# Kernel optimization log

Measured on AMD Instinct MI355X. Metric: run time of the kernel, lower is better.

## Reference

```python
"""Hybrid diffusion / flow-matching backbone: one inference step serving two request groups with shared weights.

Group (i), context pass: x_prompt (BATCH, SEQ, D_MODEL) runs through the context path of DEPTH layers (modulated by c_ctx, context reads only context).
Group (ii), denoising step: x_sample (DEC_BATCH, DEC_SEQ, D_MODEL) latent grid tokens (row = t // GRID_W, col = t % GRID_W),
conditioned by c (DEC_BATCH, D_MODEL), reading cached context tensors of PAST_LEN tokens in every attention layer.

Layer pattern: even layers = chunked spatial-gating MLP (A) || order-2 Hyena long convolution (B) as parallel head groups
(one combined input projection, one output projection); odd layers = multi-head latent attention (C) with QK-norm,
decoupled rotary key with 2-D axial rotary on latent tokens; every layer followed by a gated ConvFFN. All sub-layers use
pre-RMSNorm + adaLN (shift, scale, gate) from SiLU(cond) through a per-layer linear map.

Inputs: cache_ckv (DEC_BATCH, N_ODD, PAST_LEN, KV_RANK), cache_krope (DEC_BATCH, N_ODD, PAST_LEN, ROPE_DIM).
Returns the tuple (y_prompt, y_sample, new_cache_ckv, new_cache_krope):
  y_prompt        (BATCH, SEQ, D_MODEL)
  y_sample        (DEC_BATCH, DEC_SEQ, D_MODEL)
  new_cache_ckv   (BATCH, N_ODD, SEQ, KV_RANK)    normalised compressed KV latent of context tokens, per attention layer
  new_cache_krope (BATCH, N_ODD, SEQ, ROPE_DIM)   decoupled (unrotated) rotary key of context tokens, per attention layer
"""
import math
import jax, jax.numpy as jnp
from jax import lax

D_MODEL = 1024
BATCH = 32
SEQ = 256
DEPTH = 4
DEC_BATCH = 8
DEC_SEQ = 4096
PAST_LEN = 256

GRID_W = 64
N_EVEN = (DEPTH + 1) // 2
N_ODD = DEPTH // 2
A_WIDTH = D_MODEL // 2
A_GROUPS = 4
A_CH = A_WIDTH // A_GROUPS
CHUNK = 128
B_WIDTH = D_MODEL // 2
HYENA_ORDER = 2
FILTER_BANDS = 16
FILTER_EMB = 2 * FILTER_BANDS + 1
FILTER_HIDDEN = 64
IN_EVEN = 2 * A_WIDTH + (HYENA_ORDER + 1) * B_WIDTH
MIX_EVEN = A_WIDTH + B_WIDTH
MLA_HEADS = 8
Q_RANK = D_MODEL // 2
KV_RANK = D_MODEL // 4
NOPE_DIM = 128
ROPE_DIM = 64
V_DIM = 128
QK_DIM = NOPE_DIM + ROPE_DIM
ROPE_BASE = 10000.0
Q_BLOCK = 128
D_FF = ((8 * D_MODEL // 3 + 127) // 128) * 128
EPS = 1e-6


def rmsnorm(x, g):
    xf = x.astype(jnp.float32)
    y = xf * lax.rsqrt(jnp.mean(xf * xf, axis=-1, keepdims=True) + EPS)
    return (y * g.astype(jnp.float32)).astype(x.dtype)


def dwconv3(x, w, b):
    xp = jnp.pad(x, ((0, 0), (1, 1), (0, 0)))
    return xp[:, :-2] * w[0] + xp[:, 1:-1] * w[1] + xp[:, 2:] * w[2] + b


def adaln(cond, w, b):
    m = jax.nn.silu(cond) @ w + b
    return jnp.split(m[:, None, :], 6, axis=-1)


def axial_rope(x, seq_len):
    rows = seq_len // GRID_W
    row = jnp.repeat(jnp.arange(rows), GRID_W)
    col = jnp.tile(jnp.arange(GRID_W), rows)
    half = ROPE_DIM // 2
    inv = 1.0 / (ROPE_BASE ** (jnp.arange(0, half, 2, dtype=jnp.float32) / half))

    def rot(xa, pos):
        ang = pos.astype(jnp.float32)[:, None] * inv[None]
        cos = jnp.cos(ang)[None, :, None, :]
        sin = jnp.sin(ang)[None, :, None, :]
        x1, x2 = jnp.split(xa.astype(jnp.float32), 2, axis=-1)
        return jnp.concatenate([x1 * cos - x2 * sin, x2 * cos + x1 * sin], axis=-1)

    xr, xc = jnp.split(x, 2, axis=-1)
    return jnp.concatenate([rot(xr, row), rot(xc, col)], axis=-1).astype(x.dtype)


def rope_heads(x, seq_len):
    return jnp.concatenate([x[..., :NOPE_DIM], axial_rope(x[..., NOPE_DIM:], seq_len)], axis=-1)


def hyena_filters(L, w1, b1, w2, b2, w3, freq, decay):
    f32 = jnp.float32
    t = jnp.arange(L, dtype=f32)
    tn = t / L
    bands = jnp.arange(1, FILTER_BANDS + 1, dtype=f32)
    ang = (2.0 * math.pi) * tn[:, None] * bands[None]
    z = jnp.concatenate([tn[:, None], jnp.sin(ang), jnp.cos(ang)], axis=-1)
    fr = freq.astype(f32)
    h = jnp.sin(fr * (z @ w1.astype(f32) + b1.astype(f32)))
    h = jnp.sin(fr * (h @ w2.astype(f32) + b2.astype(f32)))
    h = (h @ w3.astype(f32)).reshape(L, HYENA_ORDER, B_WIDTH)
    dist = jnp.abs(t - L // 2) / L
    h = h * jnp.exp(-jnp.abs(decay.astype(f32))[None] * dist[:, None, None])
    return h / (jnp.sum(jnp.abs(h), axis=0, keepdims=True) + EPS)


def long_conv(u, h, d):
    L = u.shape[1]
    n = 2 * L
    y = jnp.fft.irfft(jnp.fft.rfft(u, n=n, axis=1) * jnp.fft.rfft(h, n=n, axis=0)[None], n=n, axis=1)
    return y[:, L // 2: L // 2 + L] + u * d.astype(jnp.float32)


def even_mixer(h, P, i):
    B, L, _ = h.shape
    p = h @ P['mix_w_in'][i]
    u, v = jnp.split(jax.nn.gelu(p[..., :2 * A_WIDTH]), 2, axis=-1)
    v = v.reshape(B, L // CHUNK, CHUNK, A_GROUPS, A_CH)
    s = jnp.einsum('gpq,bnqgc->bnpgc', P['sgu_w'][i], v) + P['sgu_b'][i].T[None, None, :, :, None]
    a_out = u * s.reshape(B, L, A_WIDTH)
    xb = dwconv3(p[..., 2 * A_WIDTH:], P['hy_conv_w'][i], P['hy_conv_b'][i]).astype(jnp.float32)
    vb, x1, x2 = jnp.split(xb, 3, axis=-1)
    filt = hyena_filters(L, P['hy_f_w1'][i], P['hy_f_b1'][i], P['hy_f_w2'][i], P['hy_f_b2'][i],
                         P['hy_f_w3'][i], P['hy_f_freq'][i], P['hy_decay'][i])
    d = P['hy_d'][i]
    z = x1 * long_conv(vb, filt[:, 0], d[0])
    z = x2 * long_conv(z, filt[:, 1], d[1])
    return jnp.concatenate([a_out, z.astype(h.dtype)], axis=-1) @ P['mix_w_out'][i]


def mla_queries(h, P, j):
    B, L, _ = h.shape
    q = (rmsnorm(h @ P['mla_w_dq'][j], P['mla_q_norm'][j]) @ P['mla_w_uq'][j]).reshape(B, L, MLA_HEADS, QK_DIM)
    return rmsnorm(q, P['mla_q_head_norm'][j])


def mla_compress(h, P, j):
    dkv = h @ P['mla_w_dkv'][j]
    return rmsnorm(dkv[..., :KV_RANK], P['mla_kv_norm'][j]), dkv[..., KV_RANK:]


def mla_expand(ckv, krope, P, j):
    B, L, _ = ckv.shape
    kv = (ckv @ P['mla_w_ukv'][j]).reshape(B, L, MLA_HEADS, NOPE_DIM + V_DIM)
    k = jnp.concatenate([kv[..., :NOPE_DIM],
                         jnp.broadcast_to(krope[:, :, None, :], (B, L, MLA_HEADS, ROPE_DIM))], axis=-1)
    return rmsnorm(k, P['mla_k_head_norm'][j]), kv[..., NOPE_DIM:]


def block_attention(q, k, v):
    B, Lq, H, Dk = q.shape
    nb = Lq // Q_BLOCK
    scale = 1.0 / math.sqrt(Dk)
    qb = q.reshape(B, nb, Q_BLOCK, H, Dk).transpose(1, 0, 2, 3, 4)

    def one(qblk):
        s = jnp.einsum('bqhd,bkhd->bhqk', qblk, k).astype(jnp.float32) * scale
        pr = jax.nn.softmax(s, axis=-1)
        return jnp.einsum('bhqk,bkhd->bqhd', pr.astype(v.dtype), v)

    out = lax.map(one, qb)
    return out.transpose(1, 0, 2, 3, 4).reshape(B, Lq, H * v.shape[-1])


def conv_ffn(h, P, l):
    up = dwconv3(h @ P['ffn_w_up'][l], P['ffn_conv_w'][l], P['ffn_conv_b'][l])
    g, u = jnp.split(up, 2, axis=-1)
    return (jax.nn.silu(g) * u) @ P['ffn_w_down'][l]


def trunk(x, cond, P, ctx_cache):
    B, L, _ = x.shape
    latent = ctx_cache is not None
    new_ckv = []
    new_kr = []
    for l in range(DEPTH):
        sh1, sc1, g1, sh2, sc2, g2 = adaln(cond, P['ada_w'][l], P['ada_b'][l])
        h = rmsnorm(x, P['norm_g'][l, 0]) * (1.0 + sc1) + sh1
        if l % 2 == 0:
            out = even_mixer(h, P, l // 2)
        else:
            j = l // 2
            q = mla_queries(h, P, j)
            ckv, kr = mla_compress(h, P, j)
            k, v = mla_expand(ckv, kr, P, j)
            if latent:
                q = rope_heads(q, L)
                k = rope_heads(k, L)
                kc, vc = mla_expand(ctx_cache[0][:, j], ctx_cache[1][:, j], P, j)
                k = jnp.concatenate([k, kc], axis=1)
                v = jnp.concatenate([v, vc], axis=1)
            else:
                new_ckv.append(ckv)
                new_kr.append(kr)
            out = block_attention(q, k, v) @ P['mla_w_o'][j]
        x = x + g1 * out
        h = rmsnorm(x, P['norm_g'][l, 1]) * (1.0 + sc2) + sh2
        x = x + g2 * conv_ffn(h, P, l)
    return x, new_ckv, new_kr


def setup_inputs(seed: int = 0) -> dict:
    key = jax.random.key(seed)
    ks = iter(jax.random.split(key, 64))

    def nrm(shape, scale):
        return jax.random.normal(next(ks), shape, jnp.float32) * scale

    def gain(shape):
        return 1.0 + nrm(shape, 0.05)

    D = D_MODEL
    return {
        'x_prompt': nrm((BATCH, SEQ, D), 1.0),
        'x_sample': nrm((DEC_BATCH, DEC_SEQ, D), 1.0),
        'cache_ckv': nrm((DEC_BATCH, N_ODD, PAST_LEN, KV_RANK), 1.0),
        'cache_krope': nrm((DEC_BATCH, N_ODD, PAST_LEN, ROPE_DIM), 1.0),
        'c': nrm((DEC_BATCH, D), 1.0),
        'c_ctx': nrm((D,), 1.0),
        'ada_w': nrm((DEPTH, D, 6 * D), 0.5 * D ** -0.5),
        'ada_b': nrm((DEPTH, 6 * D), 0.02),
        'norm_g': gain((DEPTH, 2, D)),
        'mix_w_in': nrm((N_EVEN, D, IN_EVEN), D ** -0.5),
        'sgu_w': nrm((N_EVEN, A_GROUPS, CHUNK, CHUNK), CHUNK ** -0.5),
        'sgu_b': nrm((N_EVEN, A_GROUPS, CHUNK), 0.02),
        'hy_conv_w': nrm((N_EVEN, 3, (HYENA_ORDER + 1) * B_WIDTH), 3 ** -0.5),
        'hy_conv_b': nrm((N_EVEN, (HYENA_ORDER + 1) * B_WIDTH), 0.02),
        'hy_f_w1': nrm((N_EVEN, FILTER_EMB, FILTER_HIDDEN), FILTER_EMB ** -0.5),
        'hy_f_b1': nrm((N_EVEN, FILTER_HIDDEN), 0.02),
        'hy_f_w2': nrm((N_EVEN, FILTER_HIDDEN, FILTER_HIDDEN), FILTER_HIDDEN ** -0.5),
        'hy_f_b2': nrm((N_EVEN, FILTER_HIDDEN), 0.02),
        'hy_f_w3': nrm((N_EVEN, FILTER_HIDDEN, HYENA_ORDER * B_WIDTH), FILTER_HIDDEN ** -0.5),
        'hy_f_freq': 1.0 + nrm((N_EVEN, FILTER_HIDDEN), 0.1),
        'hy_decay': jax.random.uniform(next(ks), (N_EVEN, HYENA_ORDER, B_WIDTH), jnp.float32, 3.0, 15.0),
        'hy_d': nrm((N_EVEN, HYENA_ORDER, B_WIDTH), 0.1),
        'mix_w_out': nrm((N_EVEN, MIX_EVEN, D), MIX_EVEN ** -0.5),
        'mla_w_dq': nrm((N_ODD, D, Q_RANK), D ** -0.5),
        'mla_q_norm': gain((N_ODD, Q_RANK)),
        'mla_w_uq': nrm((N_ODD, Q_RANK, MLA_HEADS * QK_DIM), Q_RANK ** -0.5),
        'mla_w_dkv': nrm((N_ODD, D, KV_RANK + ROPE_DIM), D ** -0.5),
        'mla_kv_norm': gain((N_ODD, KV_RANK)),
        'mla_w_ukv': nrm((N_ODD, KV_RANK, MLA_HEADS * (NOPE_DIM + V_DIM)), KV_RANK ** -0.5),
        'mla_q_head_norm': gain((N_ODD, QK_DIM)),
        'mla_k_head_norm': gain((N_ODD, QK_DIM)),
        'mla_w_o': nrm((N_ODD, MLA_HEADS * V_DIM, D), (MLA_HEADS * V_DIM) ** -0.5),
        'ffn_w_up': nrm((DEPTH, D, 2 * D_FF), D ** -0.5),
        'ffn_conv_w': nrm((DEPTH, 3, 2 * D_FF), 3 ** -0.5),
        'ffn_conv_b': nrm((DEPTH, 2 * D_FF), 0.02),
        'ffn_w_down': nrm((DEPTH, D_FF, D), D_FF ** -0.5),
    }


def reference(x_prompt, x_sample, cache_ckv, cache_krope, c, c_ctx,
              ada_w, ada_b, norm_g,
              mix_w_in, sgu_w, sgu_b, hy_conv_w, hy_conv_b,
              hy_f_w1, hy_f_b1, hy_f_w2, hy_f_b2, hy_f_w3, hy_f_freq, hy_decay, hy_d, mix_w_out,
              mla_w_dq, mla_q_norm, mla_w_uq, mla_w_dkv, mla_kv_norm, mla_w_ukv,
              mla_q_head_norm, mla_k_head_norm, mla_w_o,
              ffn_w_up, ffn_conv_w, ffn_conv_b, ffn_w_down):
    P = {
        'ada_w': ada_w, 'ada_b': ada_b, 'norm_g': norm_g,
        'mix_w_in': mix_w_in, 'sgu_w': sgu_w, 'sgu_b': sgu_b,
        'hy_conv_w': hy_conv_w, 'hy_conv_b': hy_conv_b,
        'hy_f_w1': hy_f_w1, 'hy_f_b1': hy_f_b1, 'hy_f_w2': hy_f_w2, 'hy_f_b2': hy_f_b2,
        'hy_f_w3': hy_f_w3, 'hy_f_freq': hy_f_freq, 'hy_decay': hy_decay, 'hy_d': hy_d,
        'mix_w_out': mix_w_out,
        'mla_w_dq': mla_w_dq, 'mla_q_norm': mla_q_norm, 'mla_w_uq': mla_w_uq,
        'mla_w_dkv': mla_w_dkv, 'mla_kv_norm': mla_kv_norm, 'mla_w_ukv': mla_w_ukv,
        'mla_q_head_norm': mla_q_head_norm, 'mla_k_head_norm': mla_k_head_norm, 'mla_w_o': mla_w_o,
        'ffn_w_up': ffn_w_up, 'ffn_conv_w': ffn_conv_w, 'ffn_conv_b': ffn_conv_b, 'ffn_w_down': ffn_w_down,
    }
    y_prompt, ckv_list, kr_list = trunk(x_prompt, c_ctx[None, :], P, None)
    new_cache_ckv = jnp.stack(ckv_list, axis=1)
    new_cache_krope = jnp.stack(kr_list, axis=1)
    y_sample, _, _ = trunk(x_sample, c, P, (cache_ckv, cache_krope))
    return (y_prompt, y_sample, new_cache_ckv, new_cache_krope)
```

## Files before the change

### kernel.hip

```cpp
#include <hip/hip_runtime.h>
#include <hip/hip_cooperative_groups.h>
#include <cstdio>
namespace cg = cooperative_groups;

typedef unsigned short u16;
using bf16x8 = __attribute__((ext_vector_type(8))) short;
using f32x4 = __attribute__((ext_vector_type(4))) float;
using f32x16 = __attribute__((ext_vector_type(16))) float;
#define DI __device__ __forceinline__

constexpr int T = 40960;
constexpr int TP = 8192;
constexpr int TK = 43008;
constexpr float EPS = 1e-6f;
constexpr size_t LDS_BYTES = 139264;

constexpr size_t OFF_WMIXIN = 0;
constexpr size_t OFF_WMIXOUT = OFF_WMIXIN + (size_t)2 * 2560 * 1024 * 2;
constexpr size_t OFF_WDQKV = OFF_WMIXOUT + (size_t)2 * 1024 * 1024 * 2;
constexpr size_t OFF_WUQ = OFF_WDQKV + (size_t)2 * 1024 * 1024 * 2;
constexpr size_t OFF_WUKV = OFF_WUQ + (size_t)2 * 1536 * 512 * 2;
constexpr size_t OFF_WO = OFF_WUKV + (size_t)2 * 2048 * 256 * 2;
constexpr size_t OFF_WSGU = OFF_WO + (size_t)2 * 1024 * 1024 * 2;
constexpr size_t OFF_WUP = OFF_WSGU + (size_t)2 * 4 * 128 * 128 * 2;
constexpr size_t OFF_WDOWN = OFF_WUP + (size_t)5632 * 1024 * 2;
constexpr size_t OFF_MOD = OFF_WDOWN + (size_t)1024 * 2816 * 2;
constexpr size_t OFF_FILT = OFF_MOD + (size_t)4 * 9 * 6144 * 4;
constexpr size_t OFF_H2 = OFF_FILT + (size_t)2 * 2 * 512 * 4352 * 2;
constexpr size_t OFF_EDGE = OFF_H2 + (size_t)2 * 4352 * 64 * 4;
constexpr size_t OFF_KR = OFF_EDGE + (size_t)640 * 4 * 5632 * 2;
constexpr size_t OFF_A = OFF_KR + (size_t)TK * 64 * 2;
constexpr size_t OFF_B = OFF_A + (size_t)T * 1024 * 2;
constexpr size_t OFF_BAR = OFF_B + (size_t)346030080;
constexpr size_t WS_NEED = OFF_BAR + 256;
constexpr size_t A_H = 0, A_Z1 = 0, A_Z2 = (size_t)T * 512 * 2, A_QN = 0, A_CKV = (size_t)T * 512 * 2, A_O = 0;
constexpr size_t B_VT = 0, B_PRT = (size_t)T * 512 * 2, B_MIX = B_PRT + (size_t)T * 1536 * 2;
constexpr size_t B_DQKV = 0, B_Q = 0, B_K = (size_t)T * 1536 * 2, B_V = B_K + (size_t)TK * 1536 * 2;
constexpr size_t B_ACT = 0;
constexpr size_t VT_SAMPLE_OFF = (size_t)32 * 8 * 128 * 256;

struct Params {
  const float* in[36];
  float* out;
  char* ws;
};


constexpr int PARM_OFF = 138240;
struct PV {
  char* smem;
  DI unsigned long long ld(int k) const {
    int off = PARM_OFF + 8 * k;
    asm volatile("" : "+v"(off));
    const unsigned long long v = *(const unsigned long long*)(smem + off);
    const unsigned lo = __builtin_amdgcn_readfirstlane((unsigned)v), hi = __builtin_amdgcn_readfirstlane((unsigned)(v >> 32));
    return ((unsigned long long)hi << 32) | lo;
  }
  DI const float* in(int k) const { return (const float*)(const __attribute__((address_space(1))) float*)ld(k); }
  DI float* out() const { return (float*)(__attribute__((address_space(1))) float*)ld(36); }
  DI char* ws() const { return (char*)(__attribute__((address_space(1))) char*)ld(37); }
};

DI int TIDX() { int t = (int)__builtin_amdgcn_workitem_id_x(); asm volatile("" : "+v"(t)); return t; }
DI u16 f2bf(float x) { unsigned u = __float_as_uint(x); u += 0x7fffu + ((u >> 16) & 1u); return (u16)(u >> 16); }
DI float bf2f(u16 h) { return __uint_as_float(((unsigned)h) << 16); }
DI unsigned pack2(float a, float b) { unsigned r; asm("v_cvt_pk_bf16_f32 %0, %1, %2" : "=v"(r) : "v"(a), "v"(b)); return r; }
DI uint2 pack4(float a, float b, float c, float d) { uint2 r; r.x = pack2(a, b); r.y = pack2(c, d); return r; }
DI float lo16(unsigned w) { return __uint_as_float(w << 16); }
DI float hi16(unsigned w) { return __uint_as_float(w & 0xffff0000u); }
DI float gelu_tanh(float x) { const float y = x * (1.f + 0.044715f * x * x); return x * __builtin_amdgcn_rcpf(1.f + __builtin_amdgcn_exp2f(-2.302208198f * y)); }
DI float silu(float x) { return x * __builtin_amdgcn_rcpf(1.f + __builtin_amdgcn_exp2f(-1.4426950409f * x)); }
DI int condrow(int m) { return m < TP ? 0 : 1 + ((m - TP) >> 12); }
template <int MASK> DI float shx(float v, int lane) {
  if (MASK == 32) return __int_as_float(__builtin_amdgcn_ds_bpermute((lane ^ 32) << 2, __float_as_int(v)));
  return __int_as_float(__builtin_amdgcn_ds_swizzle(__float_as_int(v), (MASK << 10) | 0x1f));
}
DI float wave_sum(float v, int lane) {
  v += shx<32>(v, lane); v += shx<16>(v, lane); v += shx<8>(v, lane);
  v += shx<4>(v, lane); v += shx<2>(v, lane); v += shx<1>(v, lane); return v;
}
DI int opaque_i(int x) { asm volatile("" : "+s"(x)); return x; }
DI int first_unit(int base) { const int G = opaque_i((int)gridDim.x); int r = (int)blockIdx.x - (base % G); if (r < 0) r += G; return r; }
DI const float* xin_row(const PV& p, int l, int m) {
  if (l == 0) return m < TP ? p.in(0) + (size_t)m * 1024 : p.in(1) + (size_t)(m - TP) * 1024;
  return p.out() + (size_t)m * 1024;
}


DI void grid_barrier(unsigned* bar, unsigned& bar_no) {
  asm volatile("s_waitcnt vmcnt(0)" ::: "memory");
  __syncthreads();
  ++bar_no;
  if (TIDX() == 0) {
    __builtin_amdgcn_fence(__ATOMIC_RELEASE, "agent");
    asm volatile("s_waitcnt vmcnt(0)" ::: "memory");
    const unsigned target = bar_no * gridDim.x;
    __hip_atomic_fetch_add(bar, 1u, __ATOMIC_RELAXED, __HIP_MEMORY_SCOPE_AGENT);
    while (__hip_atomic_load(bar, __ATOMIC_RELAXED, __HIP_MEMORY_SCOPE_AGENT) < target) __builtin_amdgcn_s_sleep(1);
    __builtin_amdgcn_fence(__ATOMIC_ACQUIRE, "agent");
    asm volatile("s_waitcnt vmcnt(0)" ::: "memory");
  }
  __syncthreads();
}

template <int MODE>
DI int rowmap(int n, int row0) {
  if (MODE == 0) return n + row0;
  return n < 2816 ? (n >> 7) * 256 + (n & 127) : ((n - 2816) >> 7) * 256 + 128 + ((n - 2816) & 127);
}
template <int MODE>
DI void convT(const float* __restrict__ src, u16* __restrict__ dst, int K, int N, int row0, char* smem, int& base) {
  u16* tl = (u16*)smem;
  const int tid = TIDX();
  const int nN = N >> 6, nunits = (K >> 6) * nN;
  for (int u = first_unit(base); u < nunits; u += gridDim.x) {
    const int k0 = (u / nN) << 6, n0 = (u % nN) << 6;
#pragma unroll
    for (int i = 0; i < 2; ++i) {
      const int r = (tid >> 4) + 32 * i, c4 = (tid & 15) * 4;
      const float4 v = *(const float4*)(src + (size_t)(k0 + r) * N + n0 + c4);
      tl[(c4 + 0) * 72 + r] = f2bf(v.x); tl[(c4 + 1) * 72 + r] = f2bf(v.y);
      tl[(c4 + 2) * 72 + r] = f2bf(v.z); tl[(c4 + 3) * 72 + r] = f2bf(v.w);
    }
    __syncthreads();
    {
      const int n = tid >> 3, kc = (tid & 7) * 8;
      const uint4 v = *(const uint4*)(tl + n * 72 + kc);
      *(uint4*)(dst + (size_t)rowmap<MODE>(n0 + n, row0) * K + k0 + kc) = v;
    }
    __syncthreads();
  }
  base += nunits;
}

DI void convert_ffn_weights(const PV& p, int l, char* smem, int& base) {
  convT<1>(p.in(32) + (size_t)l * 1024 * 5632, (u16*)(p.ws() + OFF_WUP), 1024, 5632, 0, smem, base);
  convT<0>(p.in(35) + (size_t)l * 2816 * 1024, (u16*)(p.ws() + OFF_WDOWN), 2816, 1024, 0, smem, base);
}

DI void phase_prep(const PV& p, char* smem) {
  const int tid = TIDX();
  int base = 0;
  char* ws = p.ws();
  for (int i = 0; i < 2; ++i) {
    convT<0>(p.in(9) + (size_t)i * 1024 * 2560, (u16*)(ws + OFF_WMIXIN) + (size_t)i * 2560 * 1024, 1024, 2560, 0, smem, base);
    convT<0>(p.in(22) + (size_t)i * 1024 * 1024, (u16*)(ws + OFF_WMIXOUT) + (size_t)i * 1024 * 1024, 1024, 1024, 0, smem, base);
    convT<0>(p.in(23) + (size_t)i * 1024 * 512, (u16*)(ws + OFF_WDQKV) + (size_t)i * 1024 * 1024, 1024, 512, 0, smem, base);
    convT<0>(p.in(26) + (size_t)i * 1024 * 320, (u16*)(ws + OFF_WDQKV) + (size_t)i * 1024 * 1024, 1024, 320, 512, smem, base);
    convT<0>(p.in(25) + (size_t)i * 512 * 1536, (u16*)(ws + OFF_WUQ) + (size_t)i * 1536 * 512, 512, 1536, 0, smem, base);
    convT<0>(p.in(28) + (size_t)i * 256 * 2048, (u16*)(ws + OFF_WUKV) + (size_t)i * 2048 * 256, 256, 2048, 0, smem, base);
    convT<0>(p.in(31) + (size_t)i * 1024 * 1024, (u16*)(ws + OFF_WO) + (size_t)i * 1024 * 1024, 1024, 1024, 0, smem, base);
  }
  convert_ffn_weights(p, 0, smem, base);
  {
    const long gtid = (long)blockIdx.x * blockDim.x + tid, gsz = (long)gridDim.x * blockDim.x;
    for (long i = gtid; i < 2 * 192 * 1024; i += gsz) {
      const int j = (int)(i / (192 * 1024)), r = (int)(i % (192 * 1024));
      ((u16*)(ws + OFF_WDQKV))[(size_t)j * 1024 * 1024 + (size_t)832 * 1024 + r] = 0;
    }
    for (long i = gtid; i < 2 * 4 * 128 * 128; i += gsz) ((u16*)(ws + OFF_WSGU))[i] = f2bf(p.in(10)[i]);
  }
  {
    float* sc = (float*)smem;
    float* part = sc + 9 * 1024;
    __syncthreads();
    for (int i = tid; i < 9 * 1024; i += 512) {
      const int r = i >> 10, k = i & 1023;
      const float c = r == 0 ? p.in(5)[k] : p.in(4)[(r - 1) * 1024 + k];
      sc[i] = silu(c);
    }
    __syncthreads();
    float* MOD = (float*)(ws + OFF_MOD);
    const int nunits = 4 * 96;
    for (int u = first_unit(base); u < nunits; u += gridDim.x) {
      const int l = u / 96, n0 = (u % 96) * 64;
      const int col = n0 + (tid & 63), kg = tid >> 6;
      float acc[9];
#pragma unroll
      for (int r = 0; r < 9; ++r) acc[r] = 0.f;
      const float* w = p.in(6) + (size_t)l * 1024 * 6144 + col;
#pragma unroll 4
      for (int k = kg * 128; k < kg * 128 + 128; ++k) {
        const float wv = w[(size_t)k * 6144];
#pragma unroll
        for (int r = 0; r < 9; ++r) acc[r] += sc[r * 1024 + k] * wv;
      }
#pragma unroll
      for (int r = 0; r < 9; ++r) part[(kg * 9 + r) * 64 + (tid & 63)] = acc[r];
      __syncthreads();
      for (int i = tid; i < 576; i += 512) {
        const int r = i >> 6, cc = i & 63;
        float s = p.in(7)[l * 6144 + n0 + cc];
#pragma unroll
        for (int g = 0; g < 8; ++g) s += part[(g * 9 + r) * 64 + cc];
        MOD[(size_t)(l * 9 + r) * 6144 + n0 + cc] = s;
      }
      __syncthreads();
    }
    base += nunits;
  }
  {
    float* zf = (float*)smem;
    float* h1 = zf + 8 * 36;
    float* H2 = (float*)(ws + OFF_H2);
    const int nunits = 2 * 544;
    for (int u = first_unit(base); u < nunits; u += gridDim.x) {
      const int i = u / 544, tg0 = (u % 544) * 8;
      __syncthreads();
      if (tid < 8 * 33) {
        const int tt = tid / 33, e = tid % 33;
        const int tg = tg0 + tt;
        const float L = tg < 256 ? 256.f : 4096.f;
        const float t = tg < 256 ? (float)tg : (float)(tg - 256);
        const float tn = t / L;
        float v;
        if (e == 0) v = tn;
        else if (e <= 16) v = sinf((6.283185307179586f * tn) * (float)e);
        else v = cosf((6.283185307179586f * tn) * (float)(e - 16));
        zf[tt * 36 + e] = v;
      }
      __syncthreads();
      const int tt = tid >> 6, jj = tid & 63;
      const float fr = p.in(19)[i * 64 + jj];
      {
        float a = p.in(15)[i * 64 + jj];
        const float* w1 = p.in(14) + (size_t)i * 33 * 64 + jj;
        for (int e = 0; e < 33; ++e) a += zf[tt * 36 + e] * w1[e * 64];
        h1[tt * 64 + jj] = sinf(fr * a);
      }
      __syncthreads();
      {
        float a = p.in(17)[i * 64 + jj];
        const float* w2 = p.in(16) + (size_t)i * 64 * 64 + jj;
        for (int e = 0; e < 64; ++e) a += h1[tt * 64 + e] * w2[e * 64];
        H2[((size_t)i * 4352 + tg0 + tt) * 64 + jj] = sinf(fr * a);
      }
    }
    base += nunits;
    __syncthreads();
  }
}

DI void phase_filters(const PV& p, char* smem) {
  const int tid = TIDX();
  float* w3s = (float*)smem;
  float* red = w3s + 512;
  float* nrm = red + 512;
  float* hbuf = nrm + 8;
  const float* H2 = (const float*)(p.ws() + OFF_H2);
  u16* FILT = (u16*)(p.ws() + OFF_FILT);
  for (int u = blockIdx.x; u < 512; u += gridDim.x) {
    const int kind = (u >> 7) & 1, i = u >> 8, cg8 = (u & 127) * 8;
    const int L = kind ? 4096 : 256, tbase = kind ? 256 : 0;
    __syncthreads();
    { const int j = tid >> 3, cc = tid & 7; w3s[j * 8 + cc] = p.in(18)[((size_t)i * 64 + j) * 1024 + cg8 + cc]; }
    __syncthreads();
    const int cc = tid & 7, tq = tid >> 3;
    const int col = cg8 + cc, o = col >> 9, c = col & 511;
    const float dec = fabsf(p.in(20)[(i * 2 + o) * 512 + c]);
    float asum = 0.f;
    for (int t = tq; t < L; t += 64) {
      const float4* hr = (const float4*)(H2 + ((size_t)i * 4352 + tbase + t) * 64);
      float a = 0.f;
#pragma unroll
      for (int j4 = 0; j4 < 16; ++j4) {
        const float4 hv = hr[j4];
        a += hv.x * w3s[(j4 * 4 + 0) * 8 + cc]; a += hv.y * w3s[(j4 * 4 + 1) * 8 + cc];
        a += hv.z * w3s[(j4 * 4 + 2) * 8 + cc]; a += hv.w * w3s[(j4 * 4 + 3) * 8 + cc];
      }
      const float dist = fabsf((float)(t - L / 2)) / (float)L;
      a *= expf(-dec * dist);
      hbuf[cc * L + t] = a;
      asum += fabsf(a);
    }
    red[tid] = asum;
    __syncthreads();
    if (tid < 8) { float s = 0.f; for (int q = 0; q < 64; ++q) s += red[q * 8 + tid]; nrm[tid] = 1.f / (s + EPS); }
    __syncthreads();
    for (int idx = tid; idx < 8 * L; idx += 512) {
      const int c2 = idx / L, t = idx - c2 * L;
      const int col2 = cg8 + c2, o2 = col2 >> 9, cch = col2 & 511;
      FILT[((size_t)(i * 2 + o2) * 512 + cch) * 4352 + tbase + t] = f2bf(hbuf[c2 * L + t] * nrm[c2]);
    }
  }
  __syncthreads();
}

DI void phase_norm(const PV& p, int l, int part, int lx) {
  const int tid_ = TIDX(); const int lane = tid_ & 63, wid = tid_ >> 6;
  const float* MOD = (const float*)(p.ws() + OFF_MOD);
  const float* g = p.in(8) + (size_t)(l * 2 + part) * 1024;
  u16* H = (u16*)(p.ws() + OFF_A + A_H);
  for (int row = blockIdx.x * 8 + wid; row < T; row += gridDim.x * 8) {
    const float* xr = xin_row(p, lx, row);
    float4 v[4];
    float ss = 0.f;
#pragma unroll
    for (int i = 0; i < 4; ++i) {
      v[i] = *(const float4*)(xr + (i * 64 + lane) * 4);
      ss += v[i].x * v[i].x + v[i].y * v[i].y + v[i].z * v[i].z + v[i].w * v[i].w;
    }
    ss = wave_sum(ss, lane);
    const float r = rsqrtf(ss * (1.f / 1024.f) + EPS);
    const float* mr = MOD + (size_t)(l * 9 + condrow(row)) * 6144 + part * 3072;
#pragma unroll
    for (int i = 0; i < 4; ++i) {
      const int k = (i * 64 + lane) * 4;
      const float4 gv = *(const float4*)(g + k), sh = *(const float4*)(mr + k), sc = *(const float4*)(mr + 1024 + k);
      const float a = v[i].x * r * gv.x * (1.f + sc.x) + sh.x;
      const float b = v[i].y * r * gv.y * (1.f + sc.y) + sh.y;
      const float c = v[i].z * r * gv.z * (1.f + sc.z) + sh.z;
      const float d = v[i].w * r * gv.w * (1.f + sc.w) + sh.w;
      *(uint2*)(H + (size_t)row * 1024 + k) = pack4(a, b, c, d);
    }
  }
}

template <bool SWAP, class Epi, class Pre>
DI void gemm_tile(const u16* A, int lda, const u16* Bt, int ldb, int K, int m0, int n0, char* smem, Epi epi, Pre pre) {
  const int tid = TIDX(), lane = tid & 63, wid = tid >> 6;
  const int wm = wid >> 1, wn = wid & 1, fr = lane & 15, fq = lane >> 4;
  const int lrow = tid >> 3, kc = tid & 7;
  const u16* ga = A + (size_t)(m0 + lrow) * lda + kc * 8;
  const u16* gb = Bt + (size_t)(n0 + lrow) * ldb + kc * 8;
  const int soff = lrow * 128 + ((kc ^ (lrow & 7)) << 4);
  uint4 ra[4], rb[2];
  f32x4 acc[4][4];
#pragma unroll
  for (int i = 0; i < 4; ++i)
#pragma unroll
    for (int j = 0; j < 4; ++j) acc[i][j] = f32x4{0.f, 0.f, 0.f, 0.f};
  const int nk = K >> 6;
#pragma unroll
  for (int i = 0; i < 4; ++i) ra[i] = *(const uint4*)(ga + (size_t)(64 * i) * lda);
#pragma unroll
  for (int i = 0; i < 2; ++i) rb[i] = *(const uint4*)(gb + (size_t)(64 * i) * ldb);
#pragma unroll
  for (int i = 0; i < 4; ++i) *(uint4*)(smem + soff + i * 8192) = ra[i];
#pragma unroll
  for (int i = 0; i < 2; ++i) *(uint4*)(smem + 32768 + soff + i * 8192) = rb[i];
  __syncthreads();
  for (int kt = 0; kt < nk; ++kt) {
    const bool more = kt + 1 < nk;
    if (more) {
      const int k0 = (kt + 1) << 6;
#pragma unroll
      for (int i = 0; i < 4; ++i) ra[i] = *(const uint4*)(ga + (size_t)(64 * i) * lda + k0);
#pragma unroll
      for (int i = 0; i < 2; ++i) rb[i] = *(const uint4*)(gb + (size_t)(64 * i) * ldb + k0);
    }
    const char* sa = smem + (kt & 1) * 49152;
    const char* sb = sa + 32768;
#pragma unroll
    for (int ks = 0; ks < 2; ++ks) {
      bf16x8 af[4], bfv[4];
      const int co = ((ks * 4 + fq) ^ (fr & 7)) << 4;
#pragma unroll
      for (int mi = 0; mi < 4; ++mi) af[mi] = *(const bf16x8*)(sa + (wm * 64 + mi * 16 + fr) * 128 + co);
#pragma unroll
      for (int ni = 0; ni < 4; ++ni) bfv[ni] = *(const bf16x8*)(sb + (wn * 64 + ni * 16 + fr) * 128 + co);
#pragma unroll
      for (int mi = 0; mi < 4; ++mi)
#pragma unroll
        for (int ni = 0; ni < 4; ++ni)
          acc[mi][ni] = SWAP ? __builtin_amdgcn_mfma_f32_16x16x32_bf16(bfv[ni], af[mi], acc[mi][ni], 0, 0, 0)
                             : __builtin_amdgcn_mfma_f32_16x16x32_bf16(af[mi], bfv[ni], acc[mi][ni], 0, 0, 0);
    }
    if (more) {
      char* da = smem + ((kt + 1) & 1) * 49152;
#pragma unroll
      for (int i = 0; i < 4; ++i) *(uint4*)(da + soff + i * 8192) = ra[i];
#pragma unroll
      for (int i = 0; i < 2; ++i) *(uint4*)(da + 32768 + soff + i * 8192) = rb[i];
    }
    __syncthreads();
  }
  uint2 pv[4][4];
#pragma unroll
  for (int mi = 0; mi < 4; ++mi)
#pragma unroll
    for (int ni = 0; ni < 4; ++ni) {
      if (SWAP) pv[mi][ni] = pre(m0 + wm * 64 + mi * 16 + fr, n0 + wn * 64 + ni * 16 + fq * 4);
      else pv[mi][ni] = pre(m0 + wm * 64 + mi * 16 + fq * 4, n0 + wn * 64 + ni * 16 + fr);
    }
#pragma unroll
  for (int mi = 0; mi < 4; ++mi)
#pragma unroll
    for (int ni = 0; ni < 4; ++ni) {
      if (SWAP) epi(m0 + wm * 64 + mi * 16 + fr, n0 + wn * 64 + ni * 16 + fq * 4, acc[mi][ni], pv[mi][ni]);
      else epi(m0 + wm * 64 + mi * 16 + fq * 4, n0 + wn * 64 + ni * 16 + fr, acc[mi][ni], pv[mi][ni]);
    }
}

template <class F>
DI void for_tiles(int nM, int nN, int sm, int sn, F f) {
  if (gridDim.x == 256) {
    const int xcd = blockIdx.x & 7, slot = blockIdx.x >> 3;
    const int am = slot % sm, bn = slot / sm;
    const int nSN = (nN + sn - 1) / sn, nS = (nM / sm) * nSN;
    for (int st = xcd; st < nS; st += 8) {
      const int tm = (st / nSN) * sm + am, tn = (st % nSN) * sn + bn;
      if (tn < nN) f(tm, tn);
    }
  } else {
    for (int t = blockIdx.x; t < nM * nN; t += gridDim.x) f(t / nN, t % nN);
  }
}


#define LAS __attribute__((address_space(3)))
constexpr int G8_HTB = 128 * 64 * 2;
DI int g8_lds_byte(int r, int c) { const int st = (r >> 4) * 2 + (c >> 5), rr = r & 15, cc = c & 31, ob = rr * 64 + cc * 2; return st * 1024 + (ob ^ (((ob >> 9) & 1) << 5)); }
DI void g8_stage_rc(int b, int& R, int& C) { const int st = b / 1024, sb = b % 1024, swz = sb ^ (((sb >> 9) & 1) << 5); R = (st >> 1) * 16 + swz / 64; C = (st & 1) * 32 + (swz % 64) / 2; }
template <int NM, int NN, int NN1, int SM1, int SN1, int SM2, int SN2>
struct TileSched {
  static constexpr int nSN1 = NN1 / SN1, nS1 = (NM / SM1) * nSN1, nSN2 = (NN - NN1) / SN2, nS2 = (NM / SM2) * nSN2, nT = NM * NN;
  int c;
  DI void init() { c = blockIdx.x; }
  DI bool next(int i, int& pm, int& pn) const {
    if (gridDim.x == 256) {
      const int xcd = c & 7, slot = c >> 3;
      int st = xcd + 8 * i;
      if (st < nS1) { pm = (st / nSN1) * SM1 + slot % SM1; pn = (st % nSN1) * SN1 + slot / SM1; return true; }
      st -= nS1;
      if (nS2 == 0 || st >= nS2) return false;
      pm = (st / (nSN2 > 0 ? nSN2 : 1)) * SM2 + slot % SM2; pn = NN1 + (st % (nSN2 > 0 ? nSN2 : 1)) * SN2 + slot / SM2; return true;
    }
    const int L = i * (int)gridDim.x + c; if (L >= nT) return false; pm = L / NN; pn = L % NN; return true;
  }
};
template <class Sched, class Epi>
DI void gemm8(char* smem, const u16* A, const u16* Bt, int K, const Sched& S, const Epi& E) {
  LAS unsigned char* lds = (LAS unsigned char*)smem;
  const int tid = TIDX(), wid = __builtin_amdgcn_readfirstlane(tid >> 6), lane = tid & 63, wr = wid >> 2, wc = wid & 3, fr = lane & 15, fq = lane >> 4;
  const int nt = K / 64;
  unsigned voff[2];
#pragma unroll
  for (int i = 0; i < 2; ++i) { int R, C; g8_stage_rc(tid * 16 + i * 8192, R, C); voff[i] = (unsigned)(R * K + C) * 2u; }
  const size_t kstep = 128, hstep = (size_t)128 * K * 2, tstep = 2 * hstep;
  const unsigned ldsw = (unsigned)wid * 1024u;
  const int aoff = g8_lds_byte(wr * 64 + fr, fq * 8), boff = g8_lds_byte(wc * 32 + fr, fq * 8);
#define G8_SA(b, h) (((b) * 2 + (h)) * G8_HTB)
#define G8_SB(b, h) ((4 + (b) * 2 + (h)) * G8_HTB)
#define G8_STAGE(bufoff, gbase) do { _Pragma("unroll") for (int _i = 0; _i < 2; ++_i) \
    __builtin_amdgcn_global_load_lds((const unsigned*)((const char*)(gbase) + voff[_i]), (LAS unsigned*)(lds + (bufoff) + ldsw + _i * 8192), 16, 0, 0); } while (0)
#define G8_LDA(dst, b, h) do { _Pragma("unroll") for (int m = 0; m < 4; ++m) _Pragma("unroll") for (int k = 0; k < 2; ++k) dst[m][k] = *(const LAS bf16x8*)(lds + G8_SA(b, h) + aoff + m * 2048 + k * 1024); } while (0)
#define G8_LDB(dst, b, h) do { _Pragma("unroll") for (int n = 0; n < 2; ++n) _Pragma("unroll") for (int k = 0; k < 2; ++k) dst[n][k] = *(const LAS bf16x8*)(lds + G8_SB(b, h) + boff + n * 2048 + k * 1024); } while (0)
#define G8_MMA(ai, bj, At_, Bt_) do { __builtin_amdgcn_s_setprio(1); _Pragma("unroll") for (int m = 0; m < 4; ++m) _Pragma("unroll") for (int n = 0; n < 2; ++n) _Pragma("unroll") for (int k = 0; k < 2; ++k) \
    acc[ai][bj][m][n] = __builtin_amdgcn_mfma_f32_16x16x32_bf16(Bt_[n][k], At_[m][k], acc[ai][bj][m][n], 0, 0, 0); __builtin_amdgcn_s_setprio(0); } while (0)
#define G8_WAIT_V(n) asm volatile("s_waitcnt vmcnt(" #n ")" ::: "memory")
#define G8_WAIT_L(n) asm volatile("s_waitcnt lgkmcnt(" #n ")" ::: "memory")
#define G8_BAR __builtin_amdgcn_s_barrier()
#define G8_SCHED __builtin_amdgcn_sched_barrier(0)
  int cpm, cpn, npm = 0, npn = 0, ui = 0;
  if (!S.next(0, cpm, cpn)) return;
  f32x4 acc[2][2][4][2];
#pragma unroll
  for (int a = 0; a < 2; ++a)
#pragma unroll
    for (int b = 0; b < 2; ++b)
#pragma unroll
      for (int m = 0; m < 4; ++m)
#pragma unroll
        for (int n = 0; n < 2; ++n) acc[a][b][m][n] = f32x4{0.f, 0.f, 0.f, 0.f};
  bf16x8 At[4][2], B0[2][2], B1[2][2];
  const char* cA = (const char*)A + (size_t)cpm * tstep; const char* cB = (const char*)Bt + (size_t)cpn * tstep;
  G8_STAGE(G8_SB(0, 0), cB); G8_STAGE(G8_SA(0, 0), cA); G8_STAGE(G8_SB(0, 1), cB + hstep); G8_STAGE(G8_SA(0, 1), cA + hstep);
  if (wr == 1) G8_BAR;
  G8_WAIT_V(4); G8_BAR;
  G8_STAGE(G8_SB(1, 0), cB + kstep); G8_STAGE(G8_SA(1, 0), cA + kstep); G8_STAGE(G8_SB(1, 1), cB + hstep + kstep);
  G8_WAIT_V(6); G8_BAR;
  for (;;) {
    const bool has_next = S.next(ui + 1, npm, npn);
    const char* nA = has_next ? (const char*)A + (size_t)npm * tstep : cA; const char* nB = has_next ? (const char*)Bt + (size_t)npn * tstep : cB;
    for (int t = 0; t < nt; t += 2) {
      const bool last = (t == nt - 2);
      const char* a1 = cA + (size_t)(t + 1) * kstep;
      const char* a2 = last ? nA : cA + (size_t)(t + 2) * kstep; const char* b2 = last ? nB : cB + (size_t)(t + 2) * kstep;
      const char* a3 = a2 + kstep; const char* b3 = b2 + kstep;
      G8_LDB(B0, 0, 0); G8_SCHED; G8_LDA(At, 0, 0); G8_STAGE(G8_SA(1, 1), a1 + hstep);
      G8_WAIT_L(8); G8_BAR; G8_WAIT_L(0); G8_MMA(0, 0, At, B0); G8_BAR; G8_SCHED;
      G8_LDB(B1, 0, 1); G8_STAGE(G8_SB(0, 0), b2);
      G8_BAR; G8_WAIT_L(0); G8_MMA(0, 1, At, B1); G8_BAR;
      G8_LDA(At, 0, 1); G8_STAGE(G8_SA(0, 0), a2);
      G8_BAR; G8_WAIT_L(0); G8_MMA(1, 0, At, B0); G8_BAR; G8_SCHED;
      G8_STAGE(G8_SB(0, 1), b2 + hstep);
      G8_WAIT_V(6); G8_BAR; G8_MMA(1, 1, At, B1); G8_BAR;
      G8_LDB(B0, 1, 0); G8_SCHED; G8_LDA(At, 1, 0); G8_STAGE(G8_SA(0, 1), a2 + hstep);
      G8_WAIT_L(8); G8_BAR; G8_WAIT_L(0); G8_MMA(0, 0, At, B0); G8_BAR; G8_SCHED;
      G8_LDB(B1, 1, 1); G8_STAGE(G8_SB(1, 0), b3);
      G8_BAR; G8_WAIT_L(0); G8_MMA(0, 1, At, B1); G8_BAR;
      G8_LDA(At, 1, 1); G8_STAGE(G8_SA(1, 0), a3);
      G8_BAR; G8_WAIT_L(0); G8_MMA(1, 0, At, B0); G8_BAR; G8_SCHED;
      G8_STAGE(G8_SB(1, 1), b3 + hstep);
      G8_WAIT_V(6); G8_BAR; G8_MMA(1, 1, At, B1); G8_BAR;
    }
    { const int t2 = TIDX(), w2 = __builtin_amdgcn_readfirstlane(t2 >> 6), l2 = t2 & 63; E(acc, cpm, cpn, w2 >> 2, w2 & 3, l2 & 15, l2 >> 4); }
    if (!has_next) break;
#pragma unroll
    for (int a = 0; a < 2; ++a)
#pragma unroll
      for (int b = 0; b < 2; ++b)
#pragma unroll
        for (int m = 0; m < 4; ++m)
#pragma unroll
          for (int n = 0; n < 2; ++n) acc[a][b][m][n] = f32x4{0.f, 0.f, 0.f, 0.f};
    cpm = npm; cpn = npn; cA = nA; cB = nB; ++ui;
  }
  G8_WAIT_V(0);
  if (wr == 0) G8_BAR;
  G8_BAR;
#undef G8_SA
#undef G8_SB
#undef G8_STAGE
#undef G8_LDA
#undef G8_LDB
#undef G8_MMA
#undef G8_WAIT_V
#undef G8_WAIT_L
#undef G8_BAR
#undef G8_SCHED
}
template <class F> struct ElemEpi {
  F f;
  DI void operator()(const f32x4 (&acc)[2][2][4][2], int pm, int pn, int wr, int wc, int fr, int fq) const {
    const int row0 = pm * 256 + wr * 64 + fr, col0 = pn * 256 + wc * 32 + 4 * fq;
#pragma unroll
    for (int ai = 0; ai < 2; ++ai)
#pragma unroll
      for (int m = 0; m < 4; ++m)
#pragma unroll
        for (int bj = 0; bj < 2; ++bj)
#pragma unroll
          for (int n = 0; n < 2; ++n) f(row0 + ai * 128 + m * 16, col0 + bj * 128 + n * 16, acc[ai][bj][m][n]);
  }
};
template <class F> DI ElemEpi<F> make_epi(F f) { return ElemEpi<F>{f}; }
template <int NM, int NN, int NN1, int SM1, int SN1, int SM2, int SN2, class F>
DI void gemm8_job(char* smem, const u16* A, const u16* Bt, int K, F f) {
  TileSched<NM, NN, NN1, SM1, SN1, SM2, SN2> S; S.init();
  gemm8(smem, A, Bt, K, S, make_epi(f));
}

DI void phase_mix_in(const PV& p, int i, char* smem) {
  const u16* H = (const u16*)(p.ws() + OFF_A + A_H);
  const u16* W = (const u16*)(p.ws() + OFF_WMIXIN) + (size_t)i * 2560 * 1024;
  u16* MIX = (u16*)(p.ws() + OFF_B + B_MIX);
  u16* VT = (u16*)(p.ws() + OFF_B + B_VT);
  u16* PRT = (u16*)(p.ws() + OFF_B + B_PRT);
  auto epi = [=](int m, int n, f32x4 v) {
    if (n < 512) {
      *(uint2*)(MIX + (size_t)m * 1024 + n) = pack4(gelu_tanh(v[0]), gelu_tanh(v[1]), gelu_tanh(v[2]), gelu_tanh(v[3]));
    } else if (n < 1024) {
      const int nn = n - 512, g = nn >> 7, c = nn & 127, chunk = m >> 7, q = m & 127;
      u16* b = VT + ((size_t)(g * 320 + chunk) * 128 + c) * 128 + q;
#pragma unroll
      for (int j = 0; j < 4; ++j) b[j * 128] = f2bf(gelu_tanh(v[j]));
    } else {
      const int cp = n - 1024;
      size_t off; int stride;
      if (m < TP) { off = (size_t)(m & ~255) * 1536 + (size_t)cp * 256 + (m & 255); stride = 256; }
      else { const int mm = m - TP; off = (size_t)(TP + (mm & ~4095)) * 1536 + (size_t)cp * 4096 + (mm & 4095); stride = 4096; }
#pragma unroll
      for (int j = 0; j < 4; ++j) PRT[off + (size_t)j * stride] = f2bf(v[j]);
    }
  };
  gemm8_job<160, 10, 8, 8, 4, 16, 2>(smem, H, W, 1024, epi);
}

DI void phase_sgu(const PV& p, int i, char* smem) {
  const u16* VT = (const u16*)(p.ws() + OFF_B + B_VT);
  const u16* W = (const u16*)(p.ws() + OFF_WSGU) + (size_t)i * 4 * 16384;
  u16* MIX = (u16*)(p.ws() + OFF_B + B_MIX);
  const float* sb = p.in(11) + i * 512;
  for (int u = blockIdx.x; u < 640; u += gridDim.x) {
    const int g = u / 160, tm = u % 160;
    auto epi = [=](int m, int n, f32x4 v, uint2 uu) {
      const int chunk = m >> 7, c = m & 127;
      const int t = chunk * 128 + n;
      const float bias = sb[g * 128 + n];
      u16* dst = MIX + (size_t)t * 1024 + g * 128 + c;
      *(uint2*)dst = pack4(lo16(uu.x) * (v[0] + bias), hi16(uu.x) * (v[1] + bias), lo16(uu.y) * (v[2] + bias), hi16(uu.y) * (v[3] + bias));
    };
    auto pre = [=](int m, int n) { return *(const uint2*)(MIX + (size_t)((m >> 7) * 128 + n) * 1024 + g * 128 + (m & 127)); };
    gemm_tile<false>(VT + (size_t)g * 320 * 128 * 128, 128, W + (size_t)g * 16384, 128, 128, tm * 256, 0, smem, epi, pre);
  }
}

DI size_t prt_off(int kind, int b, int cp) {
  return kind ? (size_t)(TP + b * 4096) * 1536 + (size_t)cp * 4096 : (size_t)(b * 256) * 1536 + (size_t)cp * 256;
}
DI size_t zt_off(int kind, int b, int c) {
  return kind ? (size_t)(TP + b * 4096) * 512 + (size_t)c * 4096 : (size_t)(b * 256) * 512 + (size_t)c * 256;
}
DI void phase_conv(const PV& p, int i, int ord, char* smem) {
  const int tid = TIDX(), lane = tid & 63, wid = tid >> 6;
  const u16* PRT = (const u16*)(p.ws() + OFF_B + B_PRT);
  const u16* FILT = (const u16*)(p.ws() + OFF_FILT);
  const u16* Z1 = (const u16*)(p.ws() + OFF_A + A_Z1);
  u16* ZO = (u16*)(p.ws() + OFF_A + (ord ? A_Z2 : A_Z1));
  const float* cw = p.in(12) + (size_t)i * 3 * 1536;
  const float* cb = p.in(13) + (size_t)i * 1536;
  u16* hc = (u16*)smem;
  char* Ub = smem + 68096;
  for (int u = blockIdx.x; u < 1024; u += gridDim.x) {
    const int kind = u < 512 ? 1 : 0, c = u & 511;
    const int L = kind ? 4096 : 256, NB = kind ? 8 : 32, LB = L >> 6, DD = L >> 7;
    const int US = (L + 8) * 2;
    const size_t fbase = ((size_t)(i * 2 + ord) * 512 + c) * 4352 + (kind ? 256 : 0);
    __syncthreads();
    for (int idx = tid; idx < 8 * (L + 136); idx += 512) {
      const int cpy = idx / (L + 136), m = idx - cpy * (L + 136);
      const int x = L + 63 - m - cpy;
      hc[cpy * 4256 + m] = (x >= 0 && x < L) ? FILT[fbase + x] : (u16)0;
    }
    {
      const int ncr = L >> 3, total = NB * ncr;
      const float w0 = cw[c], w1 = cw[1536 + c], w2 = cw[3072 + c], bb = cb[c];
      for (int id = tid; id < total; id += 512) {
        const int b = id / ncr, t = (id - b * ncr) * 8;
        uint4 o;
        if (ord == 0) {
          const u16* src = PRT + prt_off(kind, b, c) + t;
          const uint4 raw = *(const uint4*)src;
          float e[10];
          e[0] = t > 0 ? bf2f(src[-1]) : 0.f;
          e[9] = t + 8 < L ? bf2f(src[8]) : 0.f;
          e[1] = lo16(raw.x); e[2] = hi16(raw.x); e[3] = lo16(raw.y); e[4] = hi16(raw.y);
          e[5] = lo16(raw.z); e[6] = hi16(raw.z); e[7] = lo16(raw.w); e[8] = hi16(raw.w);
          float r[8];
#pragma unroll
          for (int k = 0; k < 8; ++k) r[k] = w0 * e[k] + w1 * e[k + 1] + w2 * e[k + 2] + bb;
          o.x = pack2(r[0], r[1]); o.y = pack2(r[2], r[3]); o.z = pack2(r[4], r[5]); o.w = pack2(r[6], r[7]);
        } else {
          o = *(const uint4*)(Z1 + zt_off(kind, b, c) + t);
        }
        *(uint4*)(Ub + b * US + t * 2) = o;
      }
    }
    __syncthreads();
    const int ncols = LB * NB;
    if (wid * 64 < ncols) {
      const int il = lane & 31, q = lane >> 5;
      int t1c[2], bc[2];
#pragma unroll
      for (int nt = 0; nt < 2; ++nt) { const int col = wid * 64 + nt * 32 + il; t1c[nt] = col / NB; bc[nt] = col % NB; }
      const int t1lo = (wid * 64) / NB, t1hi = (wid * 64 + 63) / NB;
      const int dlo = max(-DD, t1lo - (LB - 1)), dhi = min(DD, t1hi);
      const int cpy = 7 - (il & 7);
      const char* abase = (const char*)hc + cpy * 8512 + 2 * (L / 2 + 63 - il - cpy + 8 * q);
      f32x16 acc[2][2];
#pragma unroll
      for (int a = 0; a < 2; ++a)
#pragma unroll
        for (int b = 0; b < 2; ++b)
#pragma unroll
          for (int r = 0; r < 16; ++r) acc[a][b][r] = 0.f;
      for (int d = dlo; d <= dhi; ++d) {
        bf16x8 bfr[2][4];
#pragma unroll
        for (int nt = 0; nt < 2; ++nt) {
          const int s1 = t1c[nt] - d;
          const bool valid = s1 >= 0 && s1 < LB;
          const char* bp = Ub + bc[nt] * US + ((valid ? s1 : 0) * 64 + 8 * q) * 2;
#pragma unroll
          for (int ks = 0; ks < 4; ++ks) {
            bf16x8 v = *(const bf16x8*)(bp + ks * 32);
            if (!valid) v = bf16x8{0, 0, 0, 0, 0, 0, 0, 0};
            bfr[nt][ks] = v;
          }
        }
#pragma unroll
        for (int mt = 0; mt < 2; ++mt)
#pragma unroll
          for (int ks = 0; ks < 4; ++ks) {
            const bf16x8 af = *(const bf16x8*)(abase + 2 * (-64 * d - 32 * mt + 16 * ks));
#pragma unroll
            for (int nt = 0; nt < 2; ++nt) acc[mt][nt] = __builtin_amdgcn_mfma_f32_32x32x16_bf16(af, bfr[nt][ks], acc[mt][nt], 0, 0, 0);
          }
      }
      const float dsk = p.in(21)[(i * 2 + ord) * 512 + c];
      const int gc = 512 * (ord + 1) + c;
      const float w0 = cw[gc], w1 = cw[1536 + gc], w2 = cw[3072 + gc], bb = cb[gc];
#pragma unroll
      for (int nt = 0; nt < 2; ++nt) {
        const int b = bc[nt];
        const u16* xrow = PRT + prt_off(kind, b, gc);
        u16* orow = ZO + zt_off(kind, b, c);
#pragma unroll
        for (int mt = 0; mt < 2; ++mt)
#pragma unroll
          for (int g = 0; g < 4; ++g) {
            const int t = 64 * t1c[nt] + mt * 32 + 8 * g + 4 * q;
            const uint2 uu = *(const uint2*)(Ub + b * US + t * 2);
            const uint2 xx = *(const uint2*)(xrow + t);
            const float em = t > 0 ? bf2f(xrow[t - 1]) : 0.f;
            const float ep = t + 4 < L ? bf2f(xrow[t + 4]) : 0.f;
            const float e0 = lo16(xx.x), e1 = hi16(xx.x), e2 = lo16(xx.y), e3 = hi16(xx.y);
            const float x0 = w0 * em + w1 * e0 + w2 * e1 + bb;
            const float x1 = w0 * e0 + w1 * e1 + w2 * e2 + bb;
            const float x2 = w0 * e1 + w1 * e2 + w2 * e3 + bb;
            const float x3 = w0 * e2 + w1 * e3 + w2 * ep + bb;
            const float y0 = acc[mt][nt][4 * g + 0] + lo16(uu.x) * dsk;
            const float y1 = acc[mt][nt][4 * g + 1] + hi16(uu.x) * dsk;
            const float y2 = acc[mt][nt][4 * g + 2] + lo16(uu.y) * dsk;
            const float y3 = acc[mt][nt][4 * g + 3] + hi16(uu.y) * dsk;
            *(uint2*)(orow + t) = pack4(x0 * y0, x1 * y1, x2 * y2, x3 * y3);
          }
      }
    }
  }
  __syncthreads();
}

DI void phase_ztrans(const PV& p, char* smem) {
  const int tid = TIDX();
  const u16* Z2 = (const u16*)(p.ws() + OFF_A + A_Z2);
  u16* MIX = (u16*)(p.ws() + OFF_B + B_MIX);
  u16* tl = (u16*)smem;
  for (int u = blockIdx.x; u < 640 * 8; u += gridDim.x) {
    const int tt0 = (u >> 3) * 64, c0 = (u & 7) * 64;
    const int kind = tt0 >= TP ? 1 : 0;
    const int b = kind ? (tt0 - TP) >> 12 : tt0 >> 8;
    const int tl0 = kind ? (tt0 - TP) & 4095 : tt0 & 255;
    __syncthreads();
    { const int c = tid >> 3, ch = tid & 7;
      *(uint4*)(tl + c * 72 + ch * 8) = *(const uint4*)(Z2 + zt_off(kind, b, c0 + c) + tl0 + ch * 8); }
    __syncthreads();
    { const int tr = tid >> 3, cc = (tid & 7) * 8;
      uint4 o;
      o.x = (unsigned)tl[(cc + 0) * 72 + tr] | ((unsigned)tl[(cc + 1) * 72 + tr] << 16);
      o.y = (unsigned)tl[(cc + 2) * 72 + tr] | ((unsigned)tl[(cc + 3) * 72 + tr] << 16);
      o.z = (unsigned)tl[(cc + 4) * 72 + tr] | ((unsigned)tl[(cc + 5) * 72 + tr] << 16);
      o.w = (unsigned)tl[(cc + 6) * 72 + tr] | ((unsigned)tl[(cc + 7) * 72 + tr] << 16);
      *(uint4*)(MIX + (size_t)(tt0 + tr) * 1024 + 512 + c0 + cc) = o; }
  }
  __syncthreads();
}

struct EpiResid {
  float* X; const float* x0; const float* x1; const float* gate; int lx;
  DI void operator()(const f32x4 (&acc)[2][2][4][2], int pm, int pn, int wr, int wc, int fr, int fq) const {
    const int rowt = pm * 256, col0 = pn * 256 + wc * 32 + 4 * fq;
    const float* gr = gate + (size_t)condrow(rowt) * 6144 + col0;
    const float* xb = lx == 0 ? (rowt < TP ? x0 + (size_t)rowt * 1024 : x1 + (size_t)(rowt - TP) * 1024) : X + (size_t)rowt * 1024;
    float4 g[2][2];
#pragma unroll
    for (int bj = 0; bj < 2; ++bj)
#pragma unroll
      for (int n = 0; n < 2; ++n) g[bj][n] = *(const float4*)(gr + bj * 128 + n * 16);
#pragma unroll
    for (int ai = 0; ai < 2; ++ai)
#pragma unroll
      for (int mh = 0; mh < 2; ++mh) {
        float4 xo[2][2][2];
#pragma unroll
        for (int mm = 0; mm < 2; ++mm)
#pragma unroll
          for (int bj = 0; bj < 2; ++bj)
#pragma unroll
            for (int n = 0; n < 2; ++n)
              xo[mm][bj][n] = *(const float4*)(xb + (size_t)(wr * 64 + fr + ai * 128 + (2 * mh + mm) * 16) * 1024 + col0 + bj * 128 + n * 16);
#pragma unroll
        for (int mm = 0; mm < 2; ++mm)
#pragma unroll
          for (int bj = 0; bj < 2; ++bj)
#pragma unroll
            for (int n = 0; n < 2; ++n) {
              const f32x4 v = acc[ai][bj][2 * mh + mm][n];
              const float4 x = xo[mm][bj][n], gg = g[bj][n];
              float4 o; o.x = x.x + gg.x * v[0]; o.y = x.y + gg.y * v[1]; o.z = x.z + gg.z * v[2]; o.w = x.w + gg.w * v[3];
              *(float4*)(X + (size_t)(rowt + wr * 64 + fr + ai * 128 + (2 * mh + mm) * 16) * 1024 + col0 + bj * 128 + n * 16) = o;
            }
      }
  }
};
DI void phase_resid_gemm(const PV& p, int l, int lx, const u16* A, int K, const u16* W, int goff, char* smem) {
  EpiResid E;
  E.X = p.out(); E.x0 = p.in(0); E.x1 = p.in(1); E.gate = (const float*)(p.ws() + OFF_MOD) + (size_t)l * 9 * 6144 + goff; E.lx = lx;
  TileSched<160, 4, 4, 8, 4, 32, 1> S; S.init();
  gemm8(smem, A, W, K, S, E);
}

DI void phase_dqkv(const PV& p, int j, char* smem) {
  const u16* H = (const u16*)(p.ws() + OFF_A + A_H);
  const u16* W = (const u16*)(p.ws() + OFF_WDQKV) + (size_t)j * 1024 * 1024;
  u16* DQKV = (u16*)(p.ws() + OFF_B + B_DQKV);
  u16* KR = (u16*)(p.ws() + OFF_KR);
  float* okr = p.out() + 46137344;
  auto epi = [=](int m, int n, f32x4 v) {
    if (n < 832) {
      const uint2 pk = pack4(v[0], v[1], v[2], v[3]);
      *(uint2*)(DQKV + (size_t)m * 896 + n) = pk;
      if (n >= 768) {
        const int e = n - 768;
        *(uint2*)(KR + (size_t)m * 64 + e) = pk;
        if (m < TP) {
          float4 o; o.x = v[0]; o.y = v[1]; o.z = v[2]; o.w = v[3];
          *(float4*)(okr + ((size_t)((m >> 8) * 2 + j) * 256 + (m & 255)) * 64 + e) = o;
        }
      }
    }
  };
  gemm8_job<160, 4, 4, 8, 4, 32, 1>(smem, H, W, 1024, epi);
}

DI void phase_mla_norms(const PV& p, int j) {
  const int tid_ = TIDX(); const int lane = tid_ & 63, wid = tid_ >> 6;
  const u16* DQKV = (const u16*)(p.ws() + OFF_B + B_DQKV);
  u16* QN = (u16*)(p.ws() + OFF_A + A_QN);
  u16* CKV = (u16*)(p.ws() + OFF_A + A_CKV);
  u16* KR = (u16*)(p.ws() + OFF_KR);
  float* ockv = p.out() + 41943040;
  const float* qn = p.in(24) + j * 512;
  const float* kvn = p.in(27) + j * 256;
  for (int t = blockIdx.x * 8 + wid; t < TK; t += gridDim.x * 8) {
    if (t < T) {
      const u16* row = DQKV + (size_t)t * 896;
      const uint4 a = *(const uint4*)(row + lane * 8);
      float q[8] = {lo16(a.x), hi16(a.x), lo16(a.y), hi16(a.y), lo16(a.z), hi16(a.z), lo16(a.w), hi16(a.w)};
      float ss = 0.f;
#pragma unroll
      for (int k = 0; k < 8; ++k) ss += q[k] * q[k];
      ss = wave_sum(ss, lane);
      const float r = rsqrtf(ss * (1.f / 512.f) + EPS);
      const float4 g0 = *(const float4*)(qn + lane * 8), g1 = *(const float4*)(qn + lane * 8 + 4);
      uint4 o;
      o.x = pack2(q[0] * r * g0.x, q[1] * r * g0.y); o.y = pack2(q[2] * r * g0.z, q[3] * r * g0.w);
      o.z = pack2(q[4] * r * g1.x, q[5] * r * g1.y); o.w = pack2(q[6] * r * g1.z, q[7] * r * g1.w);
      *(uint4*)(QN + (size_t)t * 512 + lane * 8) = o;
      const uint2 b = *(const uint2*)(row + 512 + lane * 4);
      float kv[4] = {lo16(b.x), hi16(b.x), lo16(b.y), hi16(b.y)};
      float s2 = kv[0] * kv[0] + kv[1] * kv[1] + kv[2] * kv[2] + kv[3] * kv[3];
      s2 = wave_sum(s2, lane);
      const float r2 = rsqrtf(s2 * (1.f / 256.f) + EPS);
      const float4 g2 = *(const float4*)(kvn + lane * 4);
      float4 o2; o2.x = kv[0] * r2 * g2.x; o2.y = kv[1] * r2 * g2.y; o2.z = kv[2] * r2 * g2.z; o2.w = kv[3] * r2 * g2.w;
      *(uint2*)(CKV + (size_t)t * 256 + lane * 4) = pack4(o2.x, o2.y, o2.z, o2.w);
      if (t < TP) *(float4*)(ockv + ((size_t)((t >> 8) * 2 + j) * 256 + (t & 255)) * 256 + lane * 4) = o2;
    } else {
      const int pp = t - T, b = pp >> 8, s = pp & 255;
      const float4 v = *(const float4*)(p.in(2) + ((size_t)(b * 2 + j) * 256 + s) * 256 + lane * 4);
      *(uint2*)(CKV + (size_t)t * 256 + lane * 4) = pack4(v.x, v.y, v.z, v.w);
      if (lane < 16) {
        const float4 w = *(const float4*)(p.in(3) + ((size_t)(b * 2 + j) * 256 + s) * 64 + lane * 4);
        *(uint2*)(KR + (size_t)t * 64 + lane * 4) = pack4(w.x, w.y, w.z, w.w);
      }
    }
  }
}

DI size_t vt_off(int m, int h, int d) {
  if (m < TP) return ((size_t)((m >> 8) * 8 + h) * 128 + d) * 256 + (m & 255);
  if (m < T) { const int mm = m - TP; return VT_SAMPLE_OFF + ((size_t)((mm >> 12) * 8 + h) * 128 + d) * 4352 + (mm & 4095); }
  const int mm = m - T;
  return VT_SAMPLE_OFF + ((size_t)((mm >> 8) * 8 + h) * 128 + d) * 4352 + 4096 + (mm & 255);
}
struct EpiKV {
  u16* Kb; u16* Vt;
  DI void operator()(const f32x4 (&acc)[2][2][4][2], int pm, int pn, int wr, int wc, int fr, int fq) const {
    const int h = pn;
#pragma unroll
    for (int ai = 0; ai < 2; ++ai)
#pragma unroll
      for (int m = 0; m < 4; ++m) {
        const int row = pm * 256 + ai * 128 + wr * 64 + m * 16 + fr;
        u16* kd = Kb + ((size_t)row * 8 + h) * 192 + wc * 32 + 4 * fq;
        const size_t ls = row < TP ? 256 : 4352;
        u16* vd = Vt + vt_off(row, h, 0) + (size_t)(wc * 32 + 4 * fq) * ls;
#pragma unroll
        for (int n = 0; n < 2; ++n) {
          const f32x4 k = acc[ai][0][m][n], v = acc[ai][1][m][n];
          *(uint2*)(kd + n * 16) = pack4(k[0], k[1], k[2], k[3]);
          const unsigned p01 = pack2(v[0], v[1]), p23 = pack2(v[2], v[3]);
          u16* vv = vd + (size_t)(n * 16) * ls;
          vv[0] = (u16)p01; vv[ls] = (u16)(p01 >> 16); vv[2 * ls] = (u16)p23; vv[3 * ls] = (u16)(p23 >> 16);
        }
      }
  }
};
DI void phase_uq_ukv(const PV& p, int j, char* smem) {
  const u16* QN = (const u16*)(p.ws() + OFF_A + A_QN);
  const u16* CKV = (const u16*)(p.ws() + OFF_A + A_CKV);
  const u16* WQ = (const u16*)(p.ws() + OFF_WUQ) + (size_t)j * 1536 * 512;
  const u16* WKV = (const u16*)(p.ws() + OFF_WUKV) + (size_t)j * 2048 * 256;
  u16* Q = (u16*)(p.ws() + OFF_B + B_Q);
  u16* Kb = (u16*)(p.ws() + OFF_B + B_K);
  u16* Vt = (u16*)(p.ws() + OFF_B + B_V);
  auto epiq = [=](int m, int n, f32x4 v) { *(uint2*)(Q + (size_t)m * 1536 + n) = pack4(v[0], v[1], v[2], v[3]); };
  gemm8_job<160, 6, 4, 8, 4, 16, 2>(smem, QN, WQ, 512, epiq);
  EpiKV E; E.Kb = Kb; E.Vt = Vt;
  TileSched<168, 8, 8, 8, 4, 32, 1> S; S.init();
  gemm8(smem, CKV, WKV, 256, S, E);
}

DI void phase_finalize(const PV& p, int j) {
  const int tid_ = TIDX(); const int lane = tid_ & 63, wid = tid_ >> 6;
  const int h = lane >> 3, l8 = lane & 7;
  u16* Q = (u16*)(p.ws() + OFF_B + B_Q);
  u16* Kb = (u16*)(p.ws() + OFF_B + B_K);
  const u16* KR = (const u16*)(p.ws() + OFF_KR);
  const float QSCALE = 1.4426950408889634f * 0.07216878364870322f;
  for (int u = blockIdx.x * 8 + wid; u < T + TK; u += gridDim.x * 8) {
    const bool isq = u < T;
    const int t = isq ? u : u - T;
    u16* base = isq ? Q + (size_t)t * 1536 + h * 192 : Kb + ((size_t)t * 8 + h) * 192;
    const float* hn = (isq ? p.in(29) : p.in(30)) + j * 192;
    float v[3][8];
#pragma unroll
    for (int k = 0; k < 3; ++k) {
      const u16* src = (!isq && k == 2) ? KR + (size_t)t * 64 + 8 * l8 : base + 8 * (l8 + 8 * k);
      const uint4 a = *(const uint4*)src;
      v[k][0] = lo16(a.x); v[k][1] = hi16(a.x); v[k][2] = lo16(a.y); v[k][3] = hi16(a.y);
      v[k][4] = lo16(a.z); v[k][5] = hi16(a.z); v[k][6] = lo16(a.w); v[k][7] = hi16(a.w);
    }
    float ss = 0.f;
#pragma unroll
    for (int k = 0; k < 3; ++k)
#pragma unroll
      for (int e = 0; e < 8; ++e) ss += v[k][e] * v[k][e];
    ss += shx<1>(ss, lane); ss += shx<2>(ss, lane); ss += shx<4>(ss, lane);
    const float r = rsqrtf(ss * (1.f / 192.f) + EPS);
#pragma unroll
    for (int k = 0; k < 3; ++k) {
      const float4 g0 = *(const float4*)(hn + 8 * (l8 + 8 * k)), g1 = *(const float4*)(hn + 8 * (l8 + 8 * k) + 4);
      v[k][0] *= r * g0.x; v[k][1] *= r * g0.y; v[k][2] *= r * g0.z; v[k][3] *= r * g0.w;
      v[k][4] *= r * g1.x; v[k][5] *= r * g1.y; v[k][6] *= r * g1.z; v[k][7] *= r * g1.w;
    }
    const bool rope = t >= TP && t < T;
    {
      const int tl = (t - TP) & 4095;
      const float pos = (float)(l8 < 4 ? (tl >> 6) : (tl & 63));
#pragma unroll
      for (int e = 0; e < 8; ++e) {
        const float x = v[2][e];
        const float partner = shx<2>(x, lane);
        const int f = (l8 & 1) * 8 + e;
        const float inv = exp2f(-(float)f * (13.287712379549449f / 16.f));
        float sn, cs;
        sincosf(pos * inv, &sn, &cs);
        const float rot = (l8 & 2) ? x * cs + partner * sn : x * cs - partner * sn;
        v[2][e] = rope ? rot : x;
      }
    }
    const float sc = isq ? QSCALE : 1.f;
#pragma unroll
    for (int k = 0; k < 3; ++k) {
      uint4 o;
      o.x = pack2(v[k][0] * sc, v[k][1] * sc); o.y = pack2(v[k][2] * sc, v[k][3] * sc);
      o.z = pack2(v[k][4] * sc, v[k][5] * sc); o.w = pack2(v[k][6] * sc, v[k][7] * sc);
      *(uint4*)(base + 8 * (l8 + 8 * k)) = o;
    }
  }
}

DI void attn_item(const PV& p, int kind, int seq, int h, int q0, char* smem) {
  const int tid = TIDX(), lane = tid & 63, wid = tid >> 6;
  const int il = lane & 31, hh = lane >> 5;
  const u16* Q = (const u16*)(p.ws() + OFF_B + B_Q);
  const u16* Kb = (const u16*)(p.ws() + OFF_B + B_K);
  const u16* Vt = (const u16*)(p.ws() + OFF_B + B_V);
  u16* O = (u16*)(p.ws() + OFF_A + A_O);
  const int Lk = kind ? 4352 : 256, nkt = Lk >> 6;
  const u16* vbase = Vt + (kind ? VT_SAMPLE_OFF + (size_t)(seq * 8 + h) * 128 * 4352 : (size_t)(seq * 8 + h) * 128 * 256);
  const int tq = q0 + wid * 32 + il;
  bf16x8 qf[12];
#pragma unroll
  for (int ks = 0; ks < 12; ++ks) qf[ks] = *(const bf16x8*)(Q + ((size_t)tq * 8 + h) * 192 + 16 * ks + 8 * hh);
  f32x16 oacc[4];
#pragma unroll
  for (int a = 0; a < 4; ++a)
#pragma unroll
    for (int r = 0; r < 16; ++r) oacc[a][r] = 0.f;
  float mrun = -INFINITY, lrun = 0.f;
  const int sw = (il >> 1) & 7;
  int ko[4], vo[8];
#pragma unroll
  for (int a = 0; a < 4; ++a) ko[a] = il * 384 + (((2 * a + hh) ^ sw) << 4);
#pragma unroll
  for (int c = 0; c < 8; ++c) vo[c] = il * 128 + 8 * hh + ((c ^ sw) << 4);
  LAS unsigned char* lds = (LAS unsigned char*)smem;
  unsigned kso[3], vso[2];
#pragma unroll
  for (int i = 0; i < 3; ++i) {
    const int id = tid + 512 * i, r = id / 24, pc = id - r * 24;
    const int ch = (pc & ~7) | ((pc & 7) ^ ((r >> 1) & 7));
    kso[i] = (unsigned)(r * 3072 + ch * 16);
  }
#pragma unroll
  for (int i = 0; i < 2; ++i) {
    const int id = tid + 512 * i, dd = id >> 3, pc = id & 7;
    const int ch = pc ^ ((dd >> 1) & 7);
    vso[i] = (unsigned)(dd * Lk * 2 + ch * 16);
  }
  const unsigned ldst = (unsigned)(tid >> 6) * 1024u;
#define ATT_STAGE(kt_, s_)                                                                                      \
  {                                                                                                            \
    const int k0_ = (kt_) * 64;                                                                                \
    const int rowbase_ = kind ? (k0_ < 4096 ? TP + seq * 4096 + k0_ : T + seq * 256 + (k0_ - 4096)) : seq * 256 + k0_; \
    const char* kg_ = (const char*)(Kb + ((size_t)rowbase_ * 8 + h) * 192);                                     \
    const char* vg_ = (const char*)(vbase + k0_);                                                              \
    _Pragma("unroll") for (int i_ = 0; i_ < 3; ++i_)                                                           \
      __builtin_amdgcn_global_load_lds((const unsigned*)(kg_ + kso[i_]), (LAS unsigned*)(lds + (s_) * 40960 + ldst + i_ * 8192), 16, 0, 0); \
    _Pragma("unroll") for (int i_ = 0; i_ < 2; ++i_)                                                           \
      __builtin_amdgcn_global_load_lds((const unsigned*)(vg_ + vso[i_]), (LAS unsigned*)(lds + (s_) * 40960 + 24576 + ldst + i_ * 8192), 16, 0, 0); \
  }
  __syncthreads();
  ATT_STAGE(0, 0)
  asm volatile("s_waitcnt vmcnt(0)" ::: "memory");
  __syncthreads();
  for (int kt = 0; kt < nkt; ++kt) {
    const bool more = kt + 1 < nkt;
    if (more) ATT_STAGE(kt + 1, (kt + 1) & 1)
    const char* Ks = smem + (kt & 1) * 40960;
    const char* Vs = Ks + 24576;
    f32x16 s2[2];
    __builtin_amdgcn_s_setprio(1);
#pragma unroll
    for (int st = 0; st < 2; ++st) {
#pragma unroll
      for (int r = 0; r < 16; ++r) s2[st][r] = 0.f;
#pragma unroll
      for (int ks = 0; ks < 12; ++ks) {
        const bf16x8 kf = *(const bf16x8*)(Ks + ko[ks & 3] + st * 12288 + (ks >> 2) * 128);
        s2[st] = __builtin_amdgcn_mfma_f32_32x32x16_bf16(kf, qf[ks], s2[st], 0, 0, 0);
      }
    }
    __builtin_amdgcn_s_setprio(0);
#pragma unroll
    for (int st = 0; st < 2; ++st) {
      float mx = s2[st][0];
#pragma unroll
      for (int r = 1; r < 16; ++r) mx = fmaxf(mx, s2[st][r]);
      mx = fmaxf(mx, shx<32>(mx, lane));
      const float mnew = fmaxf(mrun, mx);
      const float alpha = __builtin_amdgcn_exp2f(mrun - mnew);
      const bool changed = mnew != mrun;
      mrun = mnew;
      float psum = 0.f;
#pragma unroll
      for (int r = 0; r < 16; ++r) { const float pv = __builtin_amdgcn_exp2f(s2[st][r] - mnew); s2[st][r] = pv; psum += pv; }
      lrun = lrun * alpha + psum;
      if (__builtin_amdgcn_ballot_w64(changed) != 0ull) {
#pragma unroll
        for (int a = 0; a < 4; ++a)
#pragma unroll
          for (int r = 0; r < 16; ++r) oacc[a][r] *= alpha;
      }
      __builtin_amdgcn_s_setprio(1);
#pragma unroll
      for (int sb = 0; sb < 2; ++sb) {
        union { bf16x8 v; unsigned w[4]; } pb;
#pragma unroll
        for (int w = 0; w < 4; ++w) pb.w[w] = pack2(s2[st][8 * sb + 2 * w], s2[st][8 * sb + 2 * w + 1]);
        const int c1 = 4 * st + 2 * sb;
#pragma unroll
        for (int dt = 0; dt < 4; ++dt) {
          union { bf16x8 v; uint2 h2[2]; } vf;
          vf.h2[0] = *(const uint2*)(Vs + vo[c1] + dt * 4096);
          vf.h2[1] = *(const uint2*)(Vs + vo[c1 + 1] + dt * 4096);
          oacc[dt] = __builtin_amdgcn_mfma_f32_32x32x16_bf16(vf.v, pb.v, oacc[dt], 0, 0, 0);
        }
      }
      __builtin_amdgcn_s_setprio(0);
    }
    asm volatile("s_waitcnt vmcnt(0)" ::: "memory");
    __syncthreads();
  }
#undef ATT_STAGE
  const float ltot = lrun + shx<32>(lrun, lane);
  const float inv = 1.f / ltot;
#pragma unroll
  for (int dt = 0; dt < 4; ++dt)
#pragma unroll
    for (int g = 0; g < 4; ++g) {
      const int d = dt * 32 + 8 * g + 4 * hh;
      *(uint2*)(O + (size_t)tq * 1024 + h * 128 + d) =
          pack4(oacc[dt][4 * g] * inv, oacc[dt][4 * g + 1] * inv, oacc[dt][4 * g + 2] * inv, oacc[dt][4 * g + 3] * inv);
    }
}
DI void phase_attention(const PV& p, char* smem) {
  const bool xmap = gridDim.x == 256;
  const int Gq = opaque_i((int)gridDim.x);
  const int nit = xmap ? 5 : (1280 + Gq - 1) / Gq;
#pragma unroll 1
  for (int r = 0; r < nit; ++r) {
    int kind, seq, h, q0;
    if (xmap) {
      if (r < 4) {
        const int xcd = blockIdx.x & 7, slot = blockIdx.x >> 3;
        const int pair = xcd + 8 * (2 * r + (slot >> 4)), qb = slot & 15;
        kind = 1; seq = pair >> 3; h = pair & 7; q0 = TP + seq * 4096 + qb * 256;
      } else {
        kind = 0; seq = blockIdx.x >> 3; h = blockIdx.x & 7; q0 = seq * 256;
      }
    } else {
      const int it = blockIdx.x + r * gridDim.x;
      if (it >= 1280) break;
      if (it < 1024) { const int pair = it >> 4, qb = it & 15; kind = 1; seq = pair >> 3; h = pair & 7; q0 = TP + seq * 4096 + qb * 256; }
      else { const int i2 = it - 1024; kind = 0; seq = i2 >> 3; h = i2 & 7; q0 = seq * 256; }
    }
    attn_item(p, kind, seq, h, q0, smem);
  }
  __syncthreads();
}

DI float dpp_ror1(float x) { return __int_as_float(__builtin_amdgcn_update_dpp(0, __float_as_int(x), 0x121, 0xf, 0xf, false)); }
DI float dpp_ror15(float x) { return __int_as_float(__builtin_amdgcn_update_dpp(0, __float_as_int(x), 0x12F, 0xf, 0xf, false)); }
struct EpiFFN {
  u16* ACT; u16* EDGE; const float* cw; const float* cb;
  DI void operator()(const f32x4 (&acc)[2][2][4][2], int pm, int pn, int wr, int wc, int fr, int fq) const {
#pragma unroll
    for (int n = 0; n < 2; ++n) {
      const int a = pn * 128 + wc * 32 + n * 16 + fq * 4;
      const float4 w0g = *(const float4*)(cw + a), w1g = *(const float4*)(cw + 5632 + a), w2g = *(const float4*)(cw + 11264 + a), bg = *(const float4*)(cb + a);
      const float4 w0u = *(const float4*)(cw + 2816 + a), w1u = *(const float4*)(cw + 5632 + 2816 + a), w2u = *(const float4*)(cw + 11264 + 2816 + a), bu = *(const float4*)(cb + 2816 + a);
#pragma unroll
      for (int ai = 0; ai < 2; ++ai) {
        const int rbase = pm * 256 + ai * 128 + wr * 64;
        const size_t erow = (size_t)(rbase >> 6) * 4;
#pragma unroll
        for (int m = 0; m < 4; ++m) {
          const int mp = m > 0 ? m - 1 : 0, mn = m < 3 ? m + 1 : 3;
          float o[4];
#define FFN_ONE(J, C)                                                                                         \
          {                                                                                                   \
            const float g = acc[ai][0][m][n][J], u = acc[ai][1][m][n][J];                                     \
            const float gpv = m > 0 ? acc[ai][0][mp][n][J] : 0.f, gnx = m < 3 ? acc[ai][0][mn][n][J] : 0.f;   \
            const float upv = m > 0 ? acc[ai][1][mp][n][J] : 0.f, unx = m < 3 ? acc[ai][1][mn][n][J] : 0.f;   \
            const float gp = dpp_ror1(fr == 15 ? gpv : g), gn = dpp_ror15(fr == 0 ? gnx : g);                \
            const float up = dpp_ror1(fr == 15 ? upv : u), un = dpp_ror15(fr == 0 ? unx : u);                \
            const float cg = w0g.C * gp + w1g.C * g + w2g.C * gn + bg.C;                                      \
            const float cu = w0u.C * up + w1u.C * u + w2u.C * un + bu.C;                                      \
            o[J] = silu(cg) * cu;                                                                             \
          }
          FFN_ONE(0, x) FFN_ONE(1, y) FFN_ONE(2, z) FFN_ONE(3, w)
#undef FFN_ONE
          *(uint2*)(ACT + (size_t)(rbase + m * 16 + fr) * 2816 + a) = pack4(o[0], o[1], o[2], o[3]);
          if ((m == 0 && fr < 2) || (m == 3 && fr >= 14)) {
            const int ri = m == 0 ? fr : fr - 12;
            u16* e = EDGE + (erow + ri) * 5632 + pn * 256 + wc * 32 + n * 16 + fq * 4;
            *(uint2*)e = pack4(acc[ai][0][m][n][0], acc[ai][0][m][n][1], acc[ai][0][m][n][2], acc[ai][0][m][n][3]);
            *(uint2*)(e + 128) = pack4(acc[ai][1][m][n][0], acc[ai][1][m][n][1], acc[ai][1][m][n][2], acc[ai][1][m][n][3]);
          }
        }
      }
    }
  }
};
DI void phase_ffn_up(const PV& p, int l, char* smem) {
  EpiFFN E;
  E.ACT = (u16*)(p.ws() + OFF_B + B_ACT); E.EDGE = (u16*)(p.ws() + OFF_EDGE);
  E.cw = p.in(33) + (size_t)l * 3 * 5632; E.cb = p.in(34) + (size_t)l * 5632;
  TileSched<160, 22, 16, 8, 4, 16, 2> S; S.init();
  gemm8(smem, (const u16*)(p.ws() + OFF_A + A_H), (const u16*)(p.ws() + OFF_WUP), 1024, S, E);
}
DI void phase_ffn_fix(const PV& p, int l) {
  const u16* EDGE = (const u16*)(p.ws() + OFF_EDGE);
  u16* ACT = (u16*)(p.ws() + OFF_B + B_ACT);
  const float* cw = p.in(33) + (size_t)l * 3 * 5632;
  const float* cb = p.in(34) + (size_t)l * 5632;
  const long gtid = (long)blockIdx.x * blockDim.x + TIDX(), gsz = (long)gridDim.x * blockDim.x;
  for (long idx = gtid; idx < (long)640 * 2 * 2816; idx += gsz) {
    const int a = (int)(idx % 2816), rr = (int)(idx / 2816), which = rr & 1, sidx = rr >> 1;
    const int t = sidx * 64 + (which ? 63 : 0);
    const int tb = which ? t + 1 : t;
    const bool seqb = tb < TP ? (tb & 255) == 0 : ((tb - TP) & 4095) == 0;
    if (seqb) continue;
    const int pc = (a >> 7) * 256 + (a & 127);
    const u16 *pr, *cu, *nx;
    if (which == 0) { pr = EDGE + ((size_t)(sidx - 1) * 4 + 3) * 5632; cu = EDGE + ((size_t)sidx * 4 + 0) * 5632; nx = EDGE + ((size_t)sidx * 4 + 1) * 5632; }
    else { pr = EDGE + ((size_t)sidx * 4 + 2) * 5632; cu = EDGE + ((size_t)sidx * 4 + 3) * 5632; nx = EDGE + ((size_t)(sidx + 1) * 4 + 0) * 5632; }
    const float g = cw[a] * bf2f(pr[pc]) + cw[5632 + a] * bf2f(cu[pc]) + cw[11264 + a] * bf2f(nx[pc]) + cb[a];
    const float uu = cw[2816 + a] * bf2f(pr[pc + 128]) + cw[5632 + 2816 + a] * bf2f(cu[pc + 128]) + cw[11264 + 2816 + a] * bf2f(nx[pc + 128]) + cb[2816 + a];
    ACT[(size_t)t * 2816 + a] = f2bf(silu(g) * uu);
  }
}

#ifndef PH
#define RUN(k, ...) __VA_ARGS__
#else
#define RUN(k, ...) if (PH == k) { __VA_ARGS__ }
#endif
extern "C" __global__ void __launch_bounds__(512) fwd_megakernel(Params kp) {
  extern __shared__ __attribute__((aligned(16))) char smem[];
  cg::grid_group grid = cg::this_grid();
  if (TIDX() == 0) {
    unsigned long long* t = (unsigned long long*)(smem + PARM_OFF);
#pragma unroll
    for (int k = 0; k < 36; ++k) t[k] = (unsigned long long)kp.in[k];
    t[36] = (unsigned long long)kp.out; t[37] = (unsigned long long)kp.ws;
  }
  __syncthreads();
  PV p; p.smem = smem;
  unsigned* bar = (unsigned*)(p.ws() + OFF_BAR);
  unsigned bar_no = 0;
  RUN(0, phase_prep(p, smem);)
  grid.sync();
  RUN(1, phase_filters(p, smem);)
  for (int l = 0; l < 4; ++l) {
    const int i = l >> 1;
    RUN(2, phase_norm(p, l, 0, l);)
    RUN(0, if (l > 0) { int base = 0; convert_ffn_weights(p, l, smem, base); })
    grid_barrier(bar, bar_no);
    if ((l & 1) == 0) {
      RUN(3, phase_mix_in(p, i, smem);)
      grid_barrier(bar, bar_no);
      RUN(4, phase_sgu(p, i, smem);)
      RUN(5, phase_conv(p, i, 0, smem);)
      grid_barrier(bar, bar_no);
      RUN(5, phase_conv(p, i, 1, smem);)
      grid_barrier(bar, bar_no);
      RUN(6, phase_ztrans(p, smem);)
      grid_barrier(bar, bar_no);
      RUN(7, phase_resid_gemm(p, l, l, (const u16*)(p.ws() + OFF_B + B_MIX), 1024, (const u16*)(p.ws() + OFF_WMIXOUT) + (size_t)i * 1024 * 1024, 2048, smem);)
      grid_barrier(bar, bar_no);
    } else {
      RUN(8, phase_dqkv(p, i, smem);)
      grid_barrier(bar, bar_no);
      RUN(9, phase_mla_norms(p, i);)
      grid_barrier(bar, bar_no);
      RUN(10, phase_uq_ukv(p, i, smem);)
      grid_barrier(bar, bar_no);
      RUN(11, phase_finalize(p, i);)
      grid_barrier(bar, bar_no);
      RUN(12, phase_attention(p, smem);)
      grid_barrier(bar, bar_no);
      RUN(7, phase_resid_gemm(p, l, l, (const u16*)(p.ws() + OFF_A + A_O), 1024, (const u16*)(p.ws() + OFF_WO) + (size_t)i * 1024 * 1024, 2048, smem);)
      grid_barrier(bar, bar_no);
    }
    RUN(2, phase_norm(p, l, 1, 1);)
    grid_barrier(bar, bar_no);
    RUN(13, phase_ffn_up(p, l, smem);)
    grid_barrier(bar, bar_no);
    RUN(14, phase_ffn_fix(p, l);)
    grid_barrier(bar, bar_no);
    RUN(7, phase_resid_gemm(p, l, 1, (const u16*)(p.ws() + OFF_B + B_ACT), 2816, (const u16*)(p.ws() + OFF_WDOWN), 5120, smem);)
    grid_barrier(bar, bar_no);
  }
}

extern "C" void kernel_launch(void* const* d_in, const int* in_sizes, int n_in,
                              void* d_out, int out_size, void* d_ws, size_t ws_size,
                              hipStream_t stream) {
  static int grid_blocks = 0;
  if (!grid_blocks) {
    int dev = 0, cus = 0, per_cu = 0;
    (void)hipGetDevice(&dev);
    (void)hipDeviceGetAttribute(&cus, hipDeviceAttributeMultiprocessorCount, dev);
    (void)hipFuncSetAttribute((const void*)fwd_megakernel, hipFuncAttributeMaxDynamicSharedMemorySize, (int)LDS_BYTES);
    (void)hipOccupancyMaxActiveBlocksPerMultiprocessor(&per_cu, fwd_megakernel, 512, LDS_BYTES);
    if (per_cu < 1) per_cu = 1;
    if (per_cu > 1) per_cu = 1;
    grid_blocks = cus * per_cu;
  }
  if (ws_size < WS_NEED) fprintf(stderr, "workspace too small: %zu < %zu\n", ws_size, (size_t)WS_NEED);
  Params p{};
  for (int i = 0; i < 36; ++i) p.in[i] = (const float*)d_in[i];
  p.out = (float*)d_out;
  p.ws = (char*)d_ws;
  (void)hipMemsetAsync((char*)d_ws + OFF_BAR, 0, 256, stream);
  void* args[] = {&p};
  hipError_t e = hipLaunchCooperativeKernel((void*)fwd_megakernel, dim3(grid_blocks), dim3(512), args, LDS_BYTES, stream);
  if (e != hipSuccess) fprintf(stderr, "cooperative launch failed: %s (grid %d)\n", hipGetErrorString(e), grid_blocks);
}
```

Measured before the change: 9.168 ms.

## Block FFN activation layout, precompute RoPE table, lazy softmax rescale, batch row loads

Several independent changes. The FFN activation is stored in a 256x64 blocked layout so the down-projection GEMM can stage A tiles contiguously. RoPE sin/cos values are precomputed once into a workspace table instead of calling sincosf per element. Flash attention now skips the rescale unless the running max grows past a threshold, merges the two half-tiles' max computation, uses permlane32_swap and loads V fragments as single 16-byte reads. Norm and QK-norm loops process two rows per wave to overlap loads, and the Hyena filter reversal is first staged into LDS. The risks are the added layout complexity and correct handling of the lazy-rescale threshold.

```diff
diff --git a/kernel.hip b/kernel.hip
--- a/kernel.hip
+++ b/kernel.hip
@@ -32,7 +32,8 @@
 constexpr size_t OFF_A = OFF_KR + (size_t)TK * 64 * 2;
 constexpr size_t OFF_B = OFF_A + (size_t)T * 1024 * 2;
 constexpr size_t OFF_BAR = OFF_B + (size_t)346030080;
-constexpr size_t WS_NEED = OFF_BAR + 256;
+constexpr size_t OFF_ROPE = OFF_BAR + 256;
+constexpr size_t WS_NEED = OFF_ROPE + 64 * 16 * 8;
 constexpr size_t A_H = 0, A_Z1 = 0, A_Z2 = (size_t)T * 512 * 2, A_QN = 0, A_CKV = (size_t)T * 512 * 2, A_O = 0;
 constexpr size_t B_VT = 0, B_PRT = (size_t)T * 512 * 2, B_MIX = B_PRT + (size_t)T * 1536 * 2;
 constexpr size_t B_DQKV = 0, B_Q = 0, B_K = (size_t)T * 1536 * 2, B_V = B_K + (size_t)TK * 1536 * 2;
@@ -159,6 +160,13 @@
       ((u16*)(ws + OFF_WDQKV))[(size_t)j * 1024 * 1024 + (size_t)832 * 1024 + r] = 0;
     }
     for (long i = gtid; i < 2 * 4 * 128 * 128; i += gsz) ((u16*)(ws + OFF_WSGU))[i] = f2bf(p.in(10)[i]);
+    for (long i = gtid; i < 64 * 16; i += gsz) {
+      const int pos = (int)(i >> 4), f = (int)(i & 15);
+      const float inv = exp2f(-(float)f * (13.287712379549449f / 16.f));
+      float sn, cs;
+      sincosf((float)pos * inv, &sn, &cs);
+      ((float2*)(ws + OFF_ROPE))[i] = make_float2(cs, sn);
+    }
   }
   {
     float* sc = (float*)smem;
@@ -291,27 +299,39 @@
   const float* MOD = (const float*)(p.ws() + OFF_MOD);
   const float* g = p.in(8) + (size_t)(l * 2 + part) * 1024;
   u16* H = (u16*)(p.ws() + OFF_A + A_H);
-  for (int row = blockIdx.x * 8 + wid; row < T; row += gridDim.x * 8) {
-    const float* xr = xin_row(p, lx, row);
-    float4 v[4];
-    float ss = 0.f;
-#pragma unroll
-    for (int i = 0; i < 4; ++i) {
-      v[i] = *(const float4*)(xr + (i * 64 + lane) * 4);
-      ss += v[i].x * v[i].x + v[i].y * v[i].y + v[i].z * v[i].z + v[i].w * v[i].w;
-    }
-    ss = wave_sum(ss, lane);
-    const float r = rsqrtf(ss * (1.f / 1024.f) + EPS);
-    const float* mr = MOD + (size_t)(l * 9 + condrow(row)) * 6144 + part * 3072;
-#pragma unroll
-    for (int i = 0; i < 4; ++i) {
-      const int k = (i * 64 + lane) * 4;
-      const float4 gv = *(const float4*)(g + k), sh = *(const float4*)(mr + k), sc = *(const float4*)(mr + 1024 + k);
-      const float a = v[i].x * r * gv.x * (1.f + sc.x) + sh.x;
-      const float b = v[i].y * r * gv.y * (1.f + sc.y) + sh.y;
-      const float c = v[i].z * r * gv.z * (1.f + sc.z) + sh.z;
-      const float d = v[i].w * r * gv.w * (1.f + sc.w) + sh.w;
-      *(uint2*)(H + (size_t)row * 1024 + k) = pack4(a, b, c, d);
+  const int stride = gridDim.x * 8;
+  for (int row0 = blockIdx.x * 8 + wid; row0 < T; row0 += 2 * stride) {
+    float4 v[2][4];
+#pragma unroll
+    for (int w = 0; w < 2; ++w) {
+      const int row = row0 + w * stride;
+      if (row < T) {
+        const float* xr = xin_row(p, lx, row);
+#pragma unroll
+        for (int i = 0; i < 4; ++i) v[w][i] = *(const float4*)(xr + (i * 64 + lane) * 4);
+      }
+    }
+#pragma unroll
+    for (int w = 0; w < 2; ++w) {
+      const int row = row0 + w * stride;
+      if (row < T) {
+        float ss = 0.f;
+#pragma unroll
+        for (int i = 0; i < 4; ++i) ss += v[w][i].x * v[w][i].x + v[w][i].y * v[w][i].y + v[w][i].z * v[w][i].z + v[w][i].w * v[w][i].w;
+        ss = wave_sum(ss, lane);
+        const float r = rsqrtf(ss * (1.f / 1024.f) + EPS);
+        const float* mr = MOD + (size_t)(l * 9 + condrow(row)) * 6144 + part * 3072;
+#pragma unroll
+        for (int i = 0; i < 4; ++i) {
+          const int k = (i * 64 + lane) * 4;
+          const float4 gv = *(const float4*)(g + k), sh = *(const float4*)(mr + k), sc = *(const float4*)(mr + 1024 + k);
+          const float a = v[w][i].x * r * gv.x * (1.f + sc.x) + sh.x;
+          const float b = v[w][i].y * r * gv.y * (1.f + sc.y) + sh.y;
+          const float c = v[w][i].z * r * gv.z * (1.f + sc.z) + sh.z;
+          const float d = v[w][i].w * r * gv.w * (1.f + sc.w) + sh.w;
+          *(uint2*)(H + (size_t)row * 1024 + k) = pack4(a, b, c, d);
+        }
+      }
     }
   }
 }
@@ -429,21 +449,24 @@
     const int L = i * (int)gridDim.x + c; if (L >= nT) return false; pm = L / NN; pn = L % NN; return true;
   }
 };
-template <class Sched, class Epi>
+template <bool ABLK = false, class Sched, class Epi>
 DI void gemm8(char* smem, const u16* A, const u16* Bt, int K, const Sched& S, const Epi& E) {
   LAS unsigned char* lds = (LAS unsigned char*)smem;
   const int tid = TIDX(), wid = __builtin_amdgcn_readfirstlane(tid >> 6), lane = tid & 63, wr = wid >> 2, wc = wid & 3, fr = lane & 15, fq = lane >> 4;
   const int nt = K / 64;
-  unsigned voff[2];
-#pragma unroll
-  for (int i = 0; i < 2; ++i) { int R, C; g8_stage_rc(tid * 16 + i * 8192, R, C); voff[i] = (unsigned)(R * K + C) * 2u; }
+  unsigned voff[2], voffA[2];
+#pragma unroll
+  for (int i = 0; i < 2; ++i) { int R, C; g8_stage_rc(tid * 16 + i * 8192, R, C); voff[i] = (unsigned)(R * K + C) * 2u; voffA[i] = ABLK ? (unsigned)(R * 64 + C) * 2u : voff[i]; }
   const size_t kstep = 128, hstep = (size_t)128 * K * 2, tstep = 2 * hstep;
+  const size_t kstepA = ABLK ? 32768 : kstep, hstepA = ABLK ? 16384 : hstep;
   const unsigned ldsw = (unsigned)wid * 1024u;
   const int aoff = g8_lds_byte(wr * 64 + fr, fq * 8), boff = g8_lds_byte(wc * 32 + fr, fq * 8);
 #define G8_SA(b, h) (((b) * 2 + (h)) * G8_HTB)
 #define G8_SB(b, h) ((4 + (b) * 2 + (h)) * G8_HTB)
 #define G8_STAGE(bufoff, gbase) do { _Pragma("unroll") for (int _i = 0; _i < 2; ++_i) \
     __builtin_amdgcn_global_load_lds((const unsigned*)((const char*)(gbase) + voff[_i]), (LAS unsigned*)(lds + (bufoff) + ldsw + _i * 8192), 16, 0, 0); } while (0)
+#define G8_STAGEA(bufoff, gbase) do { _Pragma("unroll") for (int _i = 0; _i < 2; ++_i) \
+    __builtin_amdgcn_global_load_lds((const unsigned*)((const char*)(gbase) + voffA[_i]), (LAS unsigned*)(lds + (bufoff) + ldsw + _i * 8192), 16, 0, 0); } while (0)
 #define G8_LDA(dst, b, h) do { _Pragma("unroll") for (int m = 0; m < 4; ++m) _Pragma("unroll") for (int k = 0; k < 2; ++k) dst[m][k] = *(const LAS bf16x8*)(lds + G8_SA(b, h) + aoff + m * 2048 + k * 1024); } while (0)
 #define G8_LDB(dst, b, h) do { _Pragma("unroll") for (int n = 0; n < 2; ++n) _Pragma("unroll") for (int k = 0; k < 2; ++k) dst[n][k] = *(const LAS bf16x8*)(lds + G8_SB(b, h) + boff + n * 2048 + k * 1024); } while (0)
 #define G8_MMA(ai, bj, At_, Bt_) do { __builtin_amdgcn_s_setprio(1); _Pragma("unroll") for (int m = 0; m < 4; ++m) _Pragma("unroll") for (int n = 0; n < 2; ++n) _Pragma("unroll") for (int k = 0; k < 2; ++k) \
@@ -465,32 +488,33 @@
         for (int n = 0; n < 2; ++n) acc[a][b][m][n] = f32x4{0.f, 0.f, 0.f, 0.f};
   bf16x8 At[4][2], B0[2][2], B1[2][2];
   const char* cA = (const char*)A + (size_t)cpm * tstep; const char* cB = (const char*)Bt + (size_t)cpn * tstep;
-  G8_STAGE(G8_SB(0, 0), cB); G8_STAGE(G8_SA(0, 0), cA); G8_STAGE(G8_SB(0, 1), cB + hstep); G8_STAGE(G8_SA(0, 1), cA + hstep);
+  G8_STAGE(G8_SB(0, 0), cB); G8_STAGEA(G8_SA(0, 0), cA); G8_STAGE(G8_SB(0, 1), cB + hstep); G8_STAGEA(G8_SA(0, 1), cA + hstepA);
   if (wr == 1) G8_BAR;
   G8_WAIT_V(4); G8_BAR;
-  G8_STAGE(G8_SB(1, 0), cB + kstep); G8_STAGE(G8_SA(1, 0), cA + kstep); G8_STAGE(G8_SB(1, 1), cB + hstep + kstep);
+  G8_STAGE(G8_SB(1, 0), cB + kstep); G8_STAGEA(G8_SA(1, 0), cA + kstepA); G8_STAGE(G8_SB(1, 1), cB + hstep + kstep);
   G8_WAIT_V(6); G8_BAR;
   for (;;) {
     const bool has_next = S.next(ui + 1, npm, npn);
     const char* nA = has_next ? (const char*)A + (size_t)npm * tstep : cA; const char* nB = has_next ? (const char*)Bt + (size_t)npn * tstep : cB;
+#pragma unroll 1
     for (int t = 0; t < nt; t += 2) {
       const bool last = (t == nt - 2);
-      const char* a1 = cA + (size_t)(t + 1) * kstep;
-      const char* a2 = last ? nA : cA + (size_t)(t + 2) * kstep; const char* b2 = last ? nB : cB + (size_t)(t + 2) * kstep;
-      const char* a3 = a2 + kstep; const char* b3 = b2 + kstep;
-      G8_LDB(B0, 0, 0); G8_SCHED; G8_LDA(At, 0, 0); G8_STAGE(G8_SA(1, 1), a1 + hstep);
+      const char* a1 = cA + (size_t)(t + 1) * kstepA;
+      const char* a2 = last ? nA : cA + (size_t)(t + 2) * kstepA; const char* b2 = last ? nB : cB + (size_t)(t + 2) * kstep;
+      const char* a3 = a2 + kstepA; const char* b3 = b2 + kstep;
+      G8_LDB(B0, 0, 0); G8_SCHED; G8_LDA(At, 0, 0); G8_STAGEA(G8_SA(1, 1), a1 + hstepA);
       G8_WAIT_L(8); G8_BAR; G8_WAIT_L(0); G8_MMA(0, 0, At, B0); G8_BAR; G8_SCHED;
       G8_LDB(B1, 0, 1); G8_STAGE(G8_SB(0, 0), b2);
       G8_BAR; G8_WAIT_L(0); G8_MMA(0, 1, At, B1); G8_BAR;
-      G8_LDA(At, 0, 1); G8_STAGE(G8_SA(0, 0), a2);
+      G8_LDA(At, 0, 1); G8_STAGEA(G8_SA(0, 0), a2);
       G8_BAR; G8_WAIT_L(0); G8_MMA(1, 0, At, B0); G8_BAR; G8_SCHED;
       G8_STAGE(G8_SB(0, 1), b2 + hstep);
       G8_WAIT_V(6); G8_BAR; G8_MMA(1, 1, At, B1); G8_BAR;
-      G8_LDB(B0, 1, 0); G8_SCHED; G8_LDA(At, 1, 0); G8_STAGE(G8_SA(0, 1), a2 + hstep);
+      G8_LDB(B0, 1, 0); G8_SCHED; G8_LDA(At, 1, 0); G8_STAGEA(G8_SA(0, 1), a2 + hstepA);
       G8_WAIT_L(8); G8_BAR; G8_WAIT_L(0); G8_MMA(0, 0, At, B0); G8_BAR; G8_SCHED;
       G8_LDB(B1, 1, 1); G8_STAGE(G8_SB(1, 0), b3);
       G8_BAR; G8_WAIT_L(0); G8_MMA(0, 1, At, B1); G8_BAR;
-      G8_LDA(At, 1, 1); G8_STAGE(G8_SA(1, 0), a3);
+      G8_LDA(At, 1, 1); G8_STAGEA(G8_SA(1, 0), a3);
       G8_BAR; G8_WAIT_L(0); G8_MMA(1, 0, At, B0); G8_BAR; G8_SCHED;
       G8_STAGE(G8_SB(1, 1), b3 + hstep);
       G8_WAIT_V(6); G8_BAR; G8_MMA(1, 1, At, B1); G8_BAR;
@@ -513,6 +537,7 @@
 #undef G8_SA
 #undef G8_SB
 #undef G8_STAGE
+#undef G8_STAGEA
 #undef G8_LDA
 #undef G8_LDB
 #undef G8_MMA
@@ -609,10 +634,16 @@
     const int US = (L + 8) * 2;
     const size_t fbase = ((size_t)(i * 2 + ord) * 512 + c) * 4352 + (kind ? 256 : 0);
     __syncthreads();
-    for (int idx = tid; idx < 8 * (L + 136); idx += 512) {
-      const int cpy = idx / (L + 136), m = idx - cpy * (L + 136);
-      const int x = L + 63 - m - cpy;
-      hc[cpy * 4256 + m] = (x >= 0 && x < L) ? FILT[fbase + x] : (u16)0;
+    {
+      u16* tmp = (u16*)Ub;
+      for (int idx = tid; idx < (L >> 3); idx += 512) *(uint4*)(tmp + idx * 8) = *(const uint4*)(FILT + fbase + idx * 8);
+      __syncthreads();
+      for (int idx = tid; idx < 8 * (L + 136); idx += 512) {
+        const int cpy = idx / (L + 136), m = idx - cpy * (L + 136);
+        const int x = L + 63 - m - cpy;
+        hc[cpy * 4256 + m] = (x >= 0 && x < L) ? tmp[x] : (u16)0;
+      }
+      __syncthreads();
     }
     {
       const int ncr = L >> 3, total = NB * ncr;
@@ -779,7 +810,8 @@
   EpiResid E;
   E.X = p.out(); E.x0 = p.in(0); E.x1 = p.in(1); E.gate = (const float*)(p.ws() + OFF_MOD) + (size_t)l * 9 * 6144 + goff; E.lx = lx;
   TileSched<160, 4, 4, 8, 4, 32, 1> S; S.init();
-  gemm8(smem, A, W, K, S, E);
+  if (K == 2816) gemm8<true>(smem, A, W, K, S, E);
+  else gemm8<false>(smem, A, W, K, S, E);
 }
 
 DI void phase_dqkv(const PV& p, int j, char* smem) {
@@ -860,21 +892,28 @@
   u16* Kb; u16* Vt;
   DI void operator()(const f32x4 (&acc)[2][2][4][2], int pm, int pn, int wr, int wc, int fr, int fq) const {
     const int h = pn;
+    const int rowt = pm * 256;
+    const unsigned ls = rowt < TP ? 256u : 4352u;
+    unsigned vbase;
+    if (rowt < TP) vbase = (unsigned)(((rowt >> 8) * 8 + h) * 128) * 256u;
+    else if (rowt < T) { const int mm = rowt - TP; vbase = (unsigned)VT_SAMPLE_OFF + (unsigned)(((mm >> 12) * 8 + h) * 128) * 4352u + (unsigned)(mm & 4095); }
+    else { const int mm = rowt - T; vbase = (unsigned)VT_SAMPLE_OFF + (unsigned)(((mm >> 8) * 8 + h) * 128) * 4352u + 4096u + (unsigned)(mm & 255); }
+    const unsigned dcol = (unsigned)(wc * 32 + 4 * fq);
 #pragma unroll
     for (int ai = 0; ai < 2; ++ai)
 #pragma unroll
       for (int m = 0; m < 4; ++m) {
-        const int row = pm * 256 + ai * 128 + wr * 64 + m * 16 + fr;
-        u16* kd = Kb + ((size_t)row * 8 + h) * 192 + wc * 32 + 4 * fq;
-        const size_t ls = row < TP ? 256 : 4352;
-        u16* vd = Vt + vt_off(row, h, 0) + (size_t)(wc * 32 + 4 * fq) * ls;
+        const int rl = ai * 128 + wr * 64 + m * 16 + fr;
+        const unsigned ko = (unsigned)((rowt + rl) * 8 + h) * 192u + dcol;
+        const unsigned frp = (unsigned)((fr & 3) | ((fr & 4) << 1) | ((fr & 8) >> 1));
+        const unsigned vo = vbase + (unsigned)(rl & ~15) + frp + dcol * ls;
 #pragma unroll
         for (int n = 0; n < 2; ++n) {
           const f32x4 k = acc[ai][0][m][n], v = acc[ai][1][m][n];
-          *(uint2*)(kd + n * 16) = pack4(k[0], k[1], k[2], k[3]);
+          *(uint2*)(Kb + (ko + n * 16)) = pack4(k[0], k[1], k[2], k[3]);
           const unsigned p01 = pack2(v[0], v[1]), p23 = pack2(v[2], v[3]);
-          u16* vv = vd + (size_t)(n * 16) * ls;
-          vv[0] = (u16)p01; vv[ls] = (u16)(p01 >> 16); vv[2 * ls] = (u16)p23; vv[3 * ls] = (u16)(p23 >> 16);
+          const unsigned vq = vo + (unsigned)(n * 16) * ls;
+          Vt[vq] = (u16)p01; Vt[vq + ls] = (u16)(p01 >> 16); Vt[vq + 2 * ls] = (u16)p23; Vt[vq + 3 * ls] = (u16)(p23 >> 16);
         }
       }
   }
@@ -900,56 +939,79 @@
   u16* Q = (u16*)(p.ws() + OFF_B + B_Q);
   u16* Kb = (u16*)(p.ws() + OFF_B + B_K);
   const u16* KR = (const u16*)(p.ws() + OFF_KR);
+  const float2* ROPE = (const float2*)(p.ws() + OFF_ROPE);
+  const float* qhn = p.in(29) + j * 192;
+  const float* khn = p.in(30) + j * 192;
   const float QSCALE = 1.4426950408889634f * 0.07216878364870322f;
-  for (int u = blockIdx.x * 8 + wid; u < T + TK; u += gridDim.x * 8) {
-    const bool isq = u < T;
-    const int t = isq ? u : u - T;
-    u16* base = isq ? Q + (size_t)t * 1536 + h * 192 : Kb + ((size_t)t * 8 + h) * 192;
-    const float* hn = (isq ? p.in(29) : p.in(30)) + j * 192;
-    float v[3][8];
-#pragma unroll
-    for (int k = 0; k < 3; ++k) {
-      const u16* src = (!isq && k == 2) ? KR + (size_t)t * 64 + 8 * l8 : base + 8 * (l8 + 8 * k);
-      const uint4 a = *(const uint4*)src;
-      v[k][0] = lo16(a.x); v[k][1] = hi16(a.x); v[k][2] = lo16(a.y); v[k][3] = hi16(a.y);
-      v[k][4] = lo16(a.z); v[k][5] = hi16(a.z); v[k][6] = lo16(a.w); v[k][7] = hi16(a.w);
-    }
-    float ss = 0.f;
-#pragma unroll
-    for (int k = 0; k < 3; ++k)
-#pragma unroll
-      for (int e = 0; e < 8; ++e) ss += v[k][e] * v[k][e];
-    ss += shx<1>(ss, lane); ss += shx<2>(ss, lane); ss += shx<4>(ss, lane);
-    const float r = rsqrtf(ss * (1.f / 192.f) + EPS);
-#pragma unroll
-    for (int k = 0; k < 3; ++k) {
-      const float4 g0 = *(const float4*)(hn + 8 * (l8 + 8 * k)), g1 = *(const float4*)(hn + 8 * (l8 + 8 * k) + 4);
-      v[k][0] *= r * g0.x; v[k][1] *= r * g0.y; v[k][2] *= r * g0.z; v[k][3] *= r * g0.w;
-      v[k][4] *= r * g1.x; v[k][5] *= r * g1.y; v[k][6] *= r * g1.z; v[k][7] *= r * g1.w;
-    }
-    const bool rope = t >= TP && t < T;
-    {
-      const int tl = (t - TP) & 4095;
-      const float pos = (float)(l8 < 4 ? (tl >> 6) : (tl & 63));
-#pragma unroll
-      for (int e = 0; e < 8; ++e) {
-        const float x = v[2][e];
-        const float partner = shx<2>(x, lane);
-        const int f = (l8 & 1) * 8 + e;
-        const float inv = exp2f(-(float)f * (13.287712379549449f / 16.f));
-        float sn, cs;
-        sincosf(pos * inv, &sn, &cs);
-        const float rot = (l8 & 2) ? x * cs + partner * sn : x * cs - partner * sn;
-        v[2][e] = rope ? rot : x;
-      }
-    }
-    const float sc = isq ? QSCALE : 1.f;
-#pragma unroll
-    for (int k = 0; k < 3; ++k) {
-      uint4 o;
-      o.x = pack2(v[k][0] * sc, v[k][1] * sc); o.y = pack2(v[k][2] * sc, v[k][3] * sc);
-      o.z = pack2(v[k][4] * sc, v[k][5] * sc); o.w = pack2(v[k][6] * sc, v[k][7] * sc);
-      *(uint4*)(base + 8 * (l8 + 8 * k)) = o;
+  const int stride = gridDim.x * 8;
+  for (int u0 = blockIdx.x * 8 + wid; u0 < T + TK; u0 += 2 * stride) {
+    uint4 raw[2][3];
+    u16* basep[2];
+#pragma unroll
+    for (int w = 0; w < 2; ++w) {
+      const int u = u0 + w * stride;
+      if (u < T + TK) {
+        const bool isq = u < T;
+        const int t = isq ? u : u - T;
+        u16* base = isq ? Q + (size_t)t * 1536 + h * 192 : Kb + ((size_t)t * 8 + h) * 192;
+        basep[w] = base;
+#pragma unroll
+        for (int k = 0; k < 3; ++k) {
+          const u16* src = (!isq && k == 2) ? KR + (size_t)t * 64 + 8 * l8 : base + 8 * (l8 + 8 * k);
+          raw[w][k] = *(const uint4*)src;
+        }
+      }
+    }
+#pragma unroll
+    for (int w = 0; w < 2; ++w) {
+      const int u = u0 + w * stride;
+      if (u < T + TK) {
+        const bool isq = u < T;
+        const int t = isq ? u : u - T;
+        const float* hn = isq ? qhn : khn;
+        float v[3][8];
+#pragma unroll
+        for (int k = 0; k < 3; ++k) {
+          const uint4 a = raw[w][k];
+          v[k][0] = lo16(a.x); v[k][1] = hi16(a.x); v[k][2] = lo16(a.y); v[k][3] = hi16(a.y);
+          v[k][4] = lo16(a.z); v[k][5] = hi16(a.z); v[k][6] = lo16(a.w); v[k][7] = hi16(a.w);
+        }
+        float ss = 0.f;
+#pragma unroll
+        for (int k = 0; k < 3; ++k)
+#pragma unroll
+          for (int e = 0; e < 8; ++e) ss += v[k][e] * v[k][e];
+        ss += shx<1>(ss, lane); ss += shx<2>(ss, lane); ss += shx<4>(ss, lane);
+        const float r = rsqrtf(ss * (1.f / 192.f) + EPS);
+#pragma unroll
+        for (int k = 0; k < 3; ++k) {
+          const float4 g0 = *(const float4*)(hn + 8 * (l8 + 8 * k)), g1 = *(const float4*)(hn + 8 * (l8 + 8 * k) + 4);
+          v[k][0] *= r * g0.x; v[k][1] *= r * g0.y; v[k][2] *= r * g0.z; v[k][3] *= r * g0.w;
+          v[k][4] *= r * g1.x; v[k][5] *= r * g1.y; v[k][6] *= r * g1.z; v[k][7] *= r * g1.w;
+        }
+        if (t >= TP && t < T) {
+          const int tl = (t - TP) & 4095;
+          const int pos = l8 < 4 ? (tl >> 6) : (tl & 63);
+          const float4* rp = (const float4*)(ROPE + pos * 16 + (l8 & 1) * 8);
+          const float4 c01 = rp[0], c23 = rp[1], c45 = rp[2], c67 = rp[3];
+          const float cs[8] = {c01.x, c01.z, c23.x, c23.z, c45.x, c45.z, c67.x, c67.z};
+          const float sn[8] = {c01.y, c01.w, c23.y, c23.w, c45.y, c45.w, c67.y, c67.w};
+#pragma unroll
+          for (int e = 0; e < 8; ++e) {
+            const float x = v[2][e];
+            const float partner = shx<2>(x, lane);
+            v[2][e] = (l8 & 2) ? x * cs[e] + partner * sn[e] : x * cs[e] - partner * sn[e];
+          }
+        }
+        const float sc = isq ? QSCALE : 1.f;
+#pragma unroll
+        for (int k = 0; k < 3; ++k) {
+          uint4 o;
+          o.x = pack2(v[k][0] * sc, v[k][1] * sc); o.y = pack2(v[k][2] * sc, v[k][3] * sc);
+          o.z = pack2(v[k][4] * sc, v[k][5] * sc); o.w = pack2(v[k][6] * sc, v[k][7] * sc);
+          *(uint4*)(basep[w] + 8 * (l8 + 8 * k)) = o;
+        }
+      }
     }
   }
 }
@@ -974,11 +1036,11 @@
     for (int r = 0; r < 16; ++r) oacc[a][r] = 0.f;
   float mrun = -INFINITY, lrun = 0.f;
   const int sw = (il >> 1) & 7;
-  int ko[4], vo[8];
+  int ko[4], vob[4];
 #pragma unroll
   for (int a = 0; a < 4; ++a) ko[a] = il * 384 + (((2 * a + hh) ^ sw) << 4);
 #pragma unroll
-  for (int c = 0; c < 8; ++c) vo[c] = il * 128 + 8 * hh + ((c ^ sw) << 4);
+  for (int c = 0; c < 4; ++c) vob[c] = il * 128 + (((2 * c + hh) ^ sw) << 4);
   LAS unsigned char* lds = (LAS unsigned char*)smem;
   unsigned kso[3], vso[2];
 #pragma unroll
@@ -1027,48 +1089,52 @@
       }
     }
     __builtin_amdgcn_s_setprio(0);
-#pragma unroll
-    for (int st = 0; st < 2; ++st) {
-      float mx = s2[st][0];
-#pragma unroll
-      for (int r = 1; r < 16; ++r) mx = fmaxf(mx, s2[st][r]);
-      mx = fmaxf(mx, shx<32>(mx, lane));
-      const float mnew = fmaxf(mrun, mx);
-      const float alpha = __builtin_amdgcn_exp2f(mrun - mnew);
-      const bool changed = mnew != mrun;
-      mrun = mnew;
+    {
+      float pmax = s2[0][0];
+#pragma unroll
+      for (int r = 1; r < 16; ++r) pmax = fmaxf(pmax, s2[0][r]);
+#pragma unroll
+      for (int r = 0; r < 16; ++r) pmax = fmaxf(pmax, s2[1][r]);
+      { auto rr = __builtin_amdgcn_permlane32_swap(__float_as_uint(pmax), __float_as_uint(pmax), false, false);
+        pmax = fmaxf(__uint_as_float(rr[0]), __uint_as_float(rr[1])); }
+      if (!__all(pmax - mrun <= 11.541560327f)) {
+        const float mn = fmaxf(mrun, pmax);
+        const float alpha = __builtin_amdgcn_exp2f(mrun - mn);
+        mrun = mn;
+        lrun *= alpha;
+#pragma unroll
+        for (int a = 0; a < 4; ++a)
+#pragma unroll
+          for (int r = 0; r < 16; ++r) oacc[a][r] *= alpha;
+      }
       float psum = 0.f;
 #pragma unroll
-      for (int r = 0; r < 16; ++r) { const float pv = __builtin_amdgcn_exp2f(s2[st][r] - mnew); s2[st][r] = pv; psum += pv; }
-      lrun = lrun * alpha + psum;
-      if (__builtin_amdgcn_ballot_w64(changed) != 0ull) {
-#pragma unroll
-        for (int a = 0; a < 4; ++a)
-#pragma unroll
-          for (int r = 0; r < 16; ++r) oacc[a][r] *= alpha;
-      }
-      __builtin_amdgcn_s_setprio(1);
+      for (int st = 0; st < 2; ++st)
+#pragma unroll
+        for (int r = 0; r < 16; ++r) { const float pv = __builtin_amdgcn_exp2f(s2[st][r] - mrun); s2[st][r] = pv; psum += pv; }
+      lrun += psum;
+    }
+    __builtin_amdgcn_s_setprio(1);
+#pragma unroll
+    for (int st = 0; st < 2; ++st)
 #pragma unroll
       for (int sb = 0; sb < 2; ++sb) {
         union { bf16x8 v; unsigned w[4]; } pb;
 #pragma unroll
         for (int w = 0; w < 4; ++w) pb.w[w] = pack2(s2[st][8 * sb + 2 * w], s2[st][8 * sb + 2 * w + 1]);
-        const int c1 = 4 * st + 2 * sb;
 #pragma unroll
         for (int dt = 0; dt < 4; ++dt) {
-          union { bf16x8 v; uint2 h2[2]; } vf;
-          vf.h2[0] = *(const uint2*)(Vs + vo[c1] + dt * 4096);
-          vf.h2[1] = *(const uint2*)(Vs + vo[c1 + 1] + dt * 4096);
-          oacc[dt] = __builtin_amdgcn_mfma_f32_32x32x16_bf16(vf.v, pb.v, oacc[dt], 0, 0, 0);
+          const bf16x8 vf = *(const bf16x8*)(Vs + vob[2 * st + sb] + dt * 4096);
+          oacc[dt] = __builtin_amdgcn_mfma_f32_32x32x16_bf16(vf, pb.v, oacc[dt], 0, 0, 0);
         }
       }
-      __builtin_amdgcn_s_setprio(0);
-    }
+    __builtin_amdgcn_s_setprio(0);
     asm volatile("s_waitcnt vmcnt(0)" ::: "memory");
     __syncthreads();
   }
 #undef ATT_STAGE
-  const float ltot = lrun + shx<32>(lrun, lane);
+  float ltot;
+  { auto rr = __builtin_amdgcn_permlane32_swap(__float_as_uint(lrun), __float_as_uint(lrun), false, false); ltot = __uint_as_float(rr[0]) + __uint_as_float(rr[1]); }
   const float inv = 1.f / ltot;
 #pragma unroll
   for (int dt = 0; dt < 4; ++dt)
@@ -1105,6 +1171,7 @@
   __syncthreads();
 }
 
+DI size_t act_blk(int t, int a) { return (size_t)(t >> 8) * (256 * 2816) + (size_t)(a >> 6) * (256 * 64) + (size_t)((t & 255) * 64 + (a & 63)); }
 DI float dpp_ror1(float x) { return __int_as_float(__builtin_amdgcn_update_dpp(0, __float_as_int(x), 0x121, 0xf, 0xf, false)); }
 DI float dpp_ror15(float x) { return __int_as_float(__builtin_amdgcn_update_dpp(0, __float_as_int(x), 0x12F, 0xf, 0xf, false)); }
 struct EpiFFN {
@@ -1136,7 +1203,7 @@
           }
           FFN_ONE(0, x) FFN_ONE(1, y) FFN_ONE(2, z) FFN_ONE(3, w)
 #undef FFN_ONE
-          *(uint2*)(ACT + (size_t)(rbase + m * 16 + fr) * 2816 + a) = pack4(o[0], o[1], o[2], o[3]);
+          *(uint2*)(ACT + act_blk(rbase + m * 16 + fr, a)) = pack4(o[0], o[1], o[2], o[3]);
           if ((m == 0 && fr < 2) || (m == 3 && fr >= 14)) {
             const int ri = m == 0 ? fr : fr - 12;
             u16* e = EDGE + (erow + ri) * 5632 + pn * 256 + wc * 32 + n * 16 + fq * 4;
@@ -1173,7 +1240,7 @@
     else { pr = EDGE + ((size_t)sidx * 4 + 2) * 5632; cu = EDGE + ((size_t)sidx * 4 + 3) * 5632; nx = EDGE + ((size_t)(sidx + 1) * 4 + 0) * 5632; }
     const float g = cw[a] * bf2f(pr[pc]) + cw[5632 + a] * bf2f(cu[pc]) + cw[11264 + a] * bf2f(nx[pc]) + cb[a];
     const float uu = cw[2816 + a] * bf2f(pr[pc + 128]) + cw[5632 + 2816 + a] * bf2f(cu[pc + 128]) + cw[11264 + 2816 + a] * bf2f(nx[pc + 128]) + cb[2816 + a];
-    ACT[(size_t)t * 2816 + a] = f2bf(silu(g) * uu);
+    ACT[act_blk(t, a)] = f2bf(silu(g) * uu);
   }
 }
 
```

New measurement: 8.733 ms. 1.05x faster.
